# Performance work log

Hardware: AMD Instinct MI355X
Metric: run time of the kernel (lower is better)

## Reference

```python
import math
import jax, jax.numpy as jnp
from jax import lax
import numpy as np

D_MODEL = 2048
BATCH = 2
SEQ = 4096
DEPTH = 4

HEAD_DIM = 64
Q_BLOCK = 128
RMS_EPS = 1e-6
MASK_VALUE = -1e30
ALIBI_MAX_EXP = 8.0
FOX_HEADS = 7
NSA_HEADS = 8
NSA_KV_GROUPS = 2
NSA_CMP_LEN = 32
NSA_CMP_STRIDE = 16
NSA_SEL_BLOCK = 64
NSA_TOP_N = 16
NSA_WINDOW = 512
NSA_FORCE_SCORE = 1e4
DIL_CONFIGS = ((128, 1), (512, 4), (2048, 16))
DIL_HEADS_PER_GROUP = 3
DIL_HEADS = DIL_HEADS_PER_GROUP * len(DIL_CONFIGS)
DIFF_HEADS = 4
DIFF_QK_DIM = 64
DIFF_V_DIM = 2 * DIFF_QK_DIM
MIX_WIDTH = (FOX_HEADS + NSA_HEADS + DIL_HEADS) * HEAD_DIM + DIFF_HEADS * DIFF_V_DIM
D_FF = ((8 * D_MODEL + 3 * 256 - 1) // (3 * 256)) * 256
NSA_KV = NSA_KV_GROUPS * HEAD_DIM
IN_SPLITS = (
    ('fox_q', FOX_HEADS * HEAD_DIM), ('fox_k', FOX_HEADS * HEAD_DIM), ('fox_v', FOX_HEADS * HEAD_DIM), ('fox_f', FOX_HEADS),
    ('nsa_q', NSA_HEADS * HEAD_DIM),
    ('nsa_cmp_k', NSA_KV), ('nsa_cmp_v', NSA_KV), ('nsa_slc_k', NSA_KV), ('nsa_slc_v', NSA_KV), ('nsa_win_k', NSA_KV), ('nsa_win_v', NSA_KV),
    ('nsa_gate', NSA_HEADS * 3),
    ('dil_q', DIL_HEADS * HEAD_DIM), ('dil_k', DIL_HEADS * HEAD_DIM), ('dil_v', DIL_HEADS * HEAD_DIM),
    ('diff_q', DIFF_HEADS * 2 * DIFF_QK_DIM), ('diff_k', DIFF_HEADS * 2 * DIFF_QK_DIM), ('diff_v', DIFF_HEADS * DIFF_V_DIM),
)
N_IN = sum(w for _, w in IN_SPLITS)


def rms_norm(x, gain):
    xf = x.astype(jnp.float32)
    y = xf * lax.rsqrt(jnp.mean(xf * xf, axis=-1, keepdims=True) + RMS_EPS)
    return (y * gain.astype(jnp.float32)).astype(x.dtype)


def masked_softmax(s, mask):
    p = jax.nn.softmax(jnp.where(mask, s, MASK_VALUE), axis=-1)
    return jnp.where(mask, p, 0.0)


def alibi_slopes(n_heads):
    return jnp.asarray(2.0 ** (-ALIBI_MAX_EXP * np.arange(1, n_heads + 1) / n_heads), jnp.float32)


def blocks_to_seq(o):
    o = jnp.moveaxis(o, 0, 1)
    return o.reshape(o.shape[0], o.shape[1] * o.shape[2], *o.shape[3:])


def fox_attention(q, k, v, f_logit, f_bias):
    B, S, H, dh = q.shape
    scale = dh ** -0.5
    log_f = jax.nn.log_sigmoid(f_logit.astype(jnp.float32) + f_bias.astype(jnp.float32))
    cum = jnp.cumsum(log_f, axis=1).transpose(0, 2, 1)
    pos = jnp.arange(S)

    def block(i):
        qs = i * Q_BLOCK
        tq = qs + jnp.arange(Q_BLOCK)
        qb = lax.dynamic_slice_in_dim(q, qs, Q_BLOCK, 1)
        cq = lax.dynamic_slice_in_dim(cum, qs, Q_BLOCK, 2)
        s = jnp.einsum('bqhd,bkhd->bhqk', qb, k).astype(jnp.float32) * scale
        s = s + cq[..., None] - cum[:, :, None, :]
        p = jax.nn.softmax(jnp.where(pos[None, :] <= tq[:, None], s, MASK_VALUE), axis=-1)
        return jnp.einsum('bhqk,bkhd->bqhd', p.astype(v.dtype), v)

    o = blocks_to_seq(lax.map(block, jnp.arange(S // Q_BLOCK)))
    return o.reshape(B, S, H * dh)


def cmp_to_sel_matrix(n_cmp, n_sel):
    a = NSA_SEL_BLOCK // NSA_CMP_STRIDE
    b = NSA_CMP_LEN // NSA_CMP_STRIDE
    j = np.arange(n_sel)[:, None, None]
    idx = a * j + np.arange(a)[None, :, None] - np.arange(b)[None, None, :]
    jj = np.broadcast_to(j, idx.shape)
    ok = (idx >= 0) & (idx < n_cmp)
    m = np.zeros((n_cmp, n_sel), np.float32)
    np.add.at(m, (idx[ok], jj[ok]), 1.0)
    return m


def nsa_attention(q, k_cmp, v_cmp, k_slc, v_slc, k_win, v_win, gate_logit, cmp_w1, cmp_w2, cmp_pos):
    B, S, H, dh = q.shape
    G = k_cmp.shape[2]
    hpg = H // G
    scale = dh ** -0.5
    slopes = alibi_slopes(H).reshape(G, hpg)[None, :, :, None, None]
    ratio = NSA_CMP_LEN // NSA_CMP_STRIDE
    n_chunk = S // NSA_CMP_STRIDE
    n_cmp = n_chunk - ratio + 1
    n_sel = S // NSA_SEL_BLOCK
    n_top = min(NSA_TOP_N, n_sel)

    def compress(t, w1, w2, pos_emb):
        ch = t.reshape(B, n_chunk, NSA_CMP_STRIDE, G, dh)
        blk = jnp.concatenate([ch[:, r:r + n_cmp] for r in range(ratio)], axis=2)
        blk = (blk + pos_emb[:, None, :]).transpose(0, 1, 3, 2, 4).reshape(B, n_cmp, G, NSA_CMP_LEN * dh)
        return jax.nn.gelu(blk @ w1) @ w2

    kc = compress(k_cmp, cmp_w1[0], cmp_w2[0], cmp_pos[0])
    vc = compress(v_cmp, cmp_w1[1], cmp_w2[1], cmp_pos[1])
    cmp_end = jnp.arange(n_cmp) * NSA_CMP_STRIDE + (NSA_CMP_LEN - 1)
    cmp_to_sel = jnp.asarray(cmp_to_sel_matrix(n_cmp, n_sel), jnp.float32)
    k_blocks = k_slc.transpose(0, 2, 1, 3).reshape(B, G, n_sel, NSA_SEL_BLOCK, dh)
    v_blocks = v_slc.transpose(0, 2, 1, 3).reshape(B, G, n_sel, NSA_SEL_BLOCK, dh)
    pad = ((0, 0), (NSA_WINDOW, 0), (0, 0), (0, 0))
    k_win_p = jnp.pad(k_win, pad)
    v_win_p = jnp.pad(v_win, pad)
    gates = jax.nn.sigmoid(gate_logit).reshape(B, S, G, hpg, 3)
    sel_ids = jnp.arange(n_sel)
    win_offsets = jnp.arange(Q_BLOCK + NSA_WINDOW) - NSA_WINDOW
    sel_offsets = jnp.arange(NSA_SEL_BLOCK)

    def block(i):
        qs = i * Q_BLOCK
        tq = qs + jnp.arange(Q_BLOCK)
        qb = lax.dynamic_slice_in_dim(q, qs, Q_BLOCK, 1).reshape(B, Q_BLOCK, G, hpg, dh)
        dist_c = (tq[:, None] - cmp_end[None, :]).astype(jnp.float32)
        s_c = jnp.einsum('bqgjd,bcgd->bgjqc', qb, kc).astype(jnp.float32) * scale - slopes * dist_c
        p_c = masked_softmax(s_c, dist_c >= 0)
        o_c = jnp.einsum('bgjqc,bcgd->bqgjd', p_c.astype(vc.dtype), vc)
        imp = jnp.einsum('bgjqc,cn->bgqn', p_c, cmp_to_sel)
        cur = (tq // NSA_SEL_BLOCK)[:, None]
        forced = (sel_ids == 0) | (sel_ids == cur) | (sel_ids == cur - 1)
        causal = sel_ids * NSA_SEL_BLOCK <= tq[:, None]
        score = jnp.where(causal, jnp.where(forced, NSA_FORCE_SCORE, imp), MASK_VALUE)
        _, top_idx = lax.top_k(score, n_top)
        flat = top_idx.reshape(B, G, Q_BLOCK * n_top)[..., None, None]
        ks = jnp.take_along_axis(k_blocks, flat, axis=2).reshape(B, G, Q_BLOCK, n_top * NSA_SEL_BLOCK, dh)
        vs = jnp.take_along_axis(v_blocks, flat, axis=2).reshape(B, G, Q_BLOCK, n_top * NSA_SEL_BLOCK, dh)
        kpos = (top_idx[..., None] * NSA_SEL_BLOCK + sel_offsets).reshape(B, G, Q_BLOCK, n_top * NSA_SEL_BLOCK)
        dist_s = (tq[:, None] - kpos).astype(jnp.float32)[:, :, None]
        s_s = jnp.einsum('bqgjd,bgqkd->bgjqk', qb, ks).astype(jnp.float32) * scale - slopes * dist_s
        p_s = masked_softmax(s_s, dist_s >= 0)
        o_s = jnp.einsum('bgjqk,bgqkd->bqgjd', p_s.astype(vs.dtype), vs)
        kw = lax.dynamic_slice_in_dim(k_win_p, qs, Q_BLOCK + NSA_WINDOW, 1)
        vw = lax.dynamic_slice_in_dim(v_win_p, qs, Q_BLOCK + NSA_WINDOW, 1)
        kpos_w = qs + win_offsets
        dist_w = tq[:, None] - kpos_w[None, :]
        mask_w = (dist_w >= 0) & (dist_w < NSA_WINDOW) & (kpos_w[None, :] >= 0)
        s_w = jnp.einsum('bqgjd,bkgd->bgjqk', qb, kw).astype(jnp.float32) * scale - slopes * dist_w.astype(jnp.float32)
        p_w = masked_softmax(s_w, mask_w)
        o_w = jnp.einsum('bgjqk,bkgd->bqgjd', p_w.astype(vw.dtype), vw)
        g = lax.dynamic_slice_in_dim(gates, qs, Q_BLOCK, 1)
        return g[..., 0:1] * o_c + g[..., 1:2] * o_s + g[..., 2:3] * o_w

    o = blocks_to_seq(lax.map(block, jnp.arange(S // Q_BLOCK)))
    return o.reshape(B, S, H * dh)


def dilated_attention(q, k, v):
    B, S, H, dh = q.shape
    scale = dh ** -0.5
    slopes = alibi_slopes(H)
    hpg = DIL_HEADS_PER_GROUP
    k_groups = [k[:, :, g * hpg:(g + 1) * hpg] for g in range(len(DIL_CONFIGS))]
    v_groups = [v[:, :, g * hpg:(g + 1) * hpg] for g in range(len(DIL_CONFIGS))]

    def block(i):
        qs = i * Q_BLOCK
        tq = qs + jnp.arange(Q_BLOCK)
        qb = lax.dynamic_slice_in_dim(q, qs, Q_BLOCK, 1)
        outs, lses = [], []
        for g, (window, dilation) in enumerate(DIL_CONFIGS):
            steps = jnp.arange(window // dilation + 1) * dilation
            kidx = tq[:, None] - steps[None, :]
            valid = kidx >= 0
            kidx = jnp.maximum(kidx, 0)
            kg = k_groups[g][:, kidx]
            vg = v_groups[g][:, kidx]
            s = jnp.einsum('bqhd,bqkhd->bhqk', qb[:, :, g * hpg:(g + 1) * hpg], kg).astype(jnp.float32) * scale
            s = s - slopes[g * hpg:(g + 1) * hpg][:, None, None] * steps.astype(jnp.float32)
            s = jnp.where(valid, s, MASK_VALUE)
            lse = jax.nn.logsumexp(s, axis=-1)
            p = jnp.exp(s - lse[..., None])
            outs.append(jnp.einsum('bhqk,bqkhd->bqhd', p.astype(vg.dtype), vg))
            lses.append(lse)
        w = jax.nn.softmax(jnp.stack(lses, axis=0), axis=0).transpose(0, 1, 3, 2)[..., None]
        return jnp.concatenate([o * w[g].astype(o.dtype) for g, o in enumerate(outs)], axis=2)

    o = blocks_to_seq(lax.map(block, jnp.arange(S // Q_BLOCK)))
    return o.reshape(B, S, H * dh)


def diff_attention(q, k, v, lam_vecs, subln_g, lam_init):
    B, S, H, _, dq = q.shape
    dv = v.shape[-1]
    scale = dq ** -0.5
    lv = lam_vecs.astype(jnp.float32)
    lam = jnp.exp(jnp.sum(lv[0] * lv[1])) - jnp.exp(jnp.sum(lv[2] * lv[3])) + lam_init
    slopes = alibi_slopes(H)[None, :, None, None, None]
    pos = jnp.arange(S)

    def block(i):
        qs = i * Q_BLOCK
        tq = qs + jnp.arange(Q_BLOCK)
        qb = lax.dynamic_slice_in_dim(q, qs, Q_BLOCK, 1)
        dist = tq[:, None] - pos[None, :]
        s = jnp.einsum('bqhmd,bkhmd->bhmqk', qb, k).astype(jnp.float32) * scale - slopes * dist.astype(jnp.float32)
        p = jax.nn.softmax(jnp.where(dist >= 0, s, MASK_VALUE), axis=-1)
        a = p[:, :, 0] - lam * p[:, :, 1]
        return jnp.einsum('bhqk,bkhd->bqhd', a.astype(v.dtype), v)

    o = blocks_to_seq(lax.map(block, jnp.arange(S // Q_BLOCK)))
    o = rms_norm(o, subln_g) * (1.0 - lam_init)
    return o.reshape(B, S, H * dv)


def hybrid_mixer(u, w_in, fox_f_bias, cmp_w1, cmp_w2, cmp_pos, diff_lambda, diff_subln_g, diff_lam_init, w_out):
    B, S, _ = u.shape
    proj = u @ w_in
    offsets = [int(o) for o in np.cumsum([w for _, w in IN_SPLITS])[:-1]]
    p = dict(zip([n for n, _ in IN_SPLITS], jnp.split(proj, offsets, axis=-1)))

    def hd(name, *shape):
        return p[name].reshape(B, S, *shape)

    o_fox = fox_attention(hd('fox_q', FOX_HEADS, HEAD_DIM), hd('fox_k', FOX_HEADS, HEAD_DIM),
                          hd('fox_v', FOX_HEADS, HEAD_DIM), p['fox_f'], fox_f_bias)
    o_nsa = nsa_attention(hd('nsa_q', NSA_HEADS, HEAD_DIM),
                          hd('nsa_cmp_k', NSA_KV_GROUPS, HEAD_DIM), hd('nsa_cmp_v', NSA_KV_GROUPS, HEAD_DIM),
                          hd('nsa_slc_k', NSA_KV_GROUPS, HEAD_DIM), hd('nsa_slc_v', NSA_KV_GROUPS, HEAD_DIM),
                          hd('nsa_win_k', NSA_KV_GROUPS, HEAD_DIM), hd('nsa_win_v', NSA_KV_GROUPS, HEAD_DIM),
                          hd('nsa_gate', NSA_HEADS, 3), cmp_w1, cmp_w2, cmp_pos)
    o_dil = dilated_attention(hd('dil_q', DIL_HEADS, HEAD_DIM), hd('dil_k', DIL_HEADS, HEAD_DIM),
                              hd('dil_v', DIL_HEADS, HEAD_DIM))
    o_diff = diff_attention(hd('diff_q', DIFF_HEADS, 2, DIFF_QK_DIM), hd('diff_k', DIFF_HEADS, 2, DIFF_QK_DIM),
                            hd('diff_v', DIFF_HEADS, DIFF_V_DIM), diff_lambda, diff_subln_g, diff_lam_init)
    o = jnp.concatenate([o_fox, o_nsa, o_dil, o_diff], axis=-1)
    return o @ w_out


def swiglu(u, w_gate, w_up, w_down):
    return (jax.nn.silu(u @ w_gate) * (u @ w_up)) @ w_down


def setup_inputs(seed: int = 0) -> dict:
    key = jax.random.key(seed)
    ks = jax.random.split(key, 18)
    D = D_MODEL

    def nrm(k, shape, scale):
        return jax.random.normal(k, shape, jnp.float32) * scale

    return {
        'x': nrm(ks[0], (BATCH, SEQ, D), 1.0),
        'c': nrm(ks[1], (BATCH, D), 1.0),
        'ada_w': nrm(ks[2], (DEPTH, D, 6 * D), 0.5 * D ** -0.5),
        'ada_b': nrm(ks[3], (DEPTH, 6 * D), 0.02),
        'norm_mix_g': 1.0 + nrm(ks[4], (DEPTH, D), 0.02),
        'norm_ffn_g': 1.0 + nrm(ks[5], (DEPTH, D), 0.02),
        'w_in': nrm(ks[6], (DEPTH, D, N_IN), D ** -0.5),
        'fox_f_bias': 3.0 + nrm(ks[7], (DEPTH, FOX_HEADS), 0.5),
        'nsa_cmp_w1': nrm(ks[8], (DEPTH, 2, NSA_CMP_LEN * HEAD_DIM, HEAD_DIM), (NSA_CMP_LEN * HEAD_DIM) ** -0.5),
        'nsa_cmp_w2': nrm(ks[9], (DEPTH, 2, HEAD_DIM, HEAD_DIM), 1.5 * HEAD_DIM ** -0.5),
        'nsa_cmp_pos': nrm(ks[10], (DEPTH, 2, NSA_CMP_LEN, HEAD_DIM), 0.1),
        'diff_lambda': nrm(ks[11], (DEPTH, 4, DIFF_QK_DIM), 0.1),
        'diff_subln_g': 1.0 + nrm(ks[12], (DEPTH, DIFF_V_DIM), 0.02),
        'w_out': nrm(ks[13], (DEPTH, MIX_WIDTH, D), MIX_WIDTH ** -0.5),
        'ffn_w_gate': nrm(ks[14], (DEPTH, D, D_FF), D ** -0.5),
        'ffn_w_up': nrm(ks[15], (DEPTH, D, D_FF), D ** -0.5),
        'ffn_w_down': nrm(ks[16], (DEPTH, D_FF, D), D_FF ** -0.5),
        'final_norm_g': 1.0 + nrm(ks[17], (D,), 0.02),
    }


def reference(x, c, ada_w, ada_b, norm_mix_g, norm_ffn_g, w_in, fox_f_bias, nsa_cmp_w1, nsa_cmp_w2,
              nsa_cmp_pos, diff_lambda, diff_subln_g, w_out, ffn_w_gate, ffn_w_up, ffn_w_down, final_norm_g):
    c_act = jax.nn.silu(c)
    h = x
    for layer in range(DEPTH):
        mod = c_act @ ada_w[layer] + ada_b[layer]
        sh1, sc1, g1, sh2, sc2, g2 = [m[:, None, :] for m in jnp.split(mod, 6, axis=-1)]
        lam_init = 0.8 - 0.6 * math.exp(-0.3 * layer)
        u = rms_norm(h, norm_mix_g[layer]) * (1.0 + sc1) + sh1
        h = h + g1 * hybrid_mixer(u, w_in[layer], fox_f_bias[layer], nsa_cmp_w1[layer], nsa_cmp_w2[layer],
                                  nsa_cmp_pos[layer], diff_lambda[layer], diff_subln_g[layer], lam_init, w_out[layer])
        u = rms_norm(h, norm_ffn_g[layer]) * (1.0 + sc2) + sh2
        h = h + g2 * swiglu(u, ffn_w_gate[layer], ffn_w_up[layer], ffn_w_down[layer])
    return rms_norm(h, final_norm_g)
```

## Files before the change

kernel.hip:

```cpp
#include <hip/hip_runtime.h>
#include <cstdio>
#include <cstdint>
namespace pg8 {
#define PG8_LAS __attribute__((address_space(3)))
typedef unsigned short bf16_t;
typedef short bf16x8 __attribute__((ext_vector_type(8)));
typedef float f32x4 __attribute__((ext_vector_type(4)));
typedef unsigned u32x4 __attribute__((ext_vector_type(4)));
constexpr int BM = 256, BK = 64, HALF = 128, HTB = HALF * BK * 2  , STAGE_BYTES = 8 * HTB, NXCD = 8, WGM = 8;

__host__ __device__ __forceinline__ int lds_byte(int r, int c) { const int st = (r >> 4) * 2 + (c >> 5), rr = r & 15, cc = c & 31, ob = rr * 64 + cc * 2; return st * 1024 + (ob ^ (((ob >> 9) & 1) << 5)); }
__host__ __device__ __forceinline__ void stage_rc(int b, int& R, int& C) { const int st = b / 1024, sb = b % 1024, swz = sb ^ (((sb >> 9) & 1) << 5); R = (st >> 1) * 16 + swz / 64; C = (st & 1) * 32 + (swz % 64) / 2; }
__host__ __device__ __forceinline__ int perm32(int rho) { const int n = rho >> 4, i = rho & 15; return 8 * (i >> 2) + 4 * n + (i & 3); }

struct Unit { int pm, pn; };
struct Gemm { const bf16_t* A; const bf16_t* Bt; int M, N, K; };

struct StaticOrder {
    int nM, nN, nwg, G, c;
    __host__ __device__ void init(int M, int N, int G_, int c_) { nM = M / BM; nN = N / BM; nwg = nM * nN; G = G_; c = c_; }
    __host__ __device__ bool next(int i, Unit& u) const {
        const long L = (long)i * G + c; if (L >= nwg) return false;
        int wgid = (int)L; { const int q = nwg / NXCD, r = nwg % NXCD, xcd = wgid % NXCD, off = wgid / NXCD; wgid = (xcd < r ? xcd * (q + 1) : r * (q + 1) + (xcd - r) * q) + off; }
        const int nig = WGM * nN, gid = wgid / nig, fm = gid * WGM, gsz = (nM - fm) < WGM ? (nM - fm) : WGM;
        u.pm = fm + ((wgid % nig) % gsz); u.pn = (wgid % nig) / gsz; return true;
    }
    __device__ __forceinline__ void a_ready(const Unit&) const {}
    __device__ __forceinline__ void done(const Unit&) const {}
};
__device__ __forceinline__ unsigned cvt_pk_bf16(float lo, float hi) { unsigned r; asm volatile("v_cvt_pk_bf16_f32 %0, %1, %2" : "=v"(r) : "v"(lo), "v"(hi)); return r; }
struct EpiBf16 {
    static constexpr bool PERM = true, AFTER_DRAIN = false;
    bf16_t* O; int ldc;
    __device__ __forceinline__ void operator()(const f32x4 (&acc)[2][2][4][2], const Unit& u, int wr, int wc, int fr, int fq) const {
        const int row0 = u.pm * BM + wr * 64 + fr; const int col0 = u.pn * BM + wc * 32 + 8 * fq;
#pragma unroll
        for (int ai = 0; ai < 2; ++ai)
#pragma unroll
            for (int m = 0; m < 4; ++m) { bf16_t* rowp = O + (size_t)(row0 + ai * HALF + m * 16) * ldc + col0;
#pragma unroll
                for (int bj = 0; bj < 2; ++bj) { const f32x4 v0 = acc[ai][bj][m][0], v1 = acc[ai][bj][m][1];
                    u32x4 w; w.x = cvt_pk_bf16(v0[0], v0[1]); w.y = cvt_pk_bf16(v0[2], v0[3]); w.z = cvt_pk_bf16(v1[0], v1[1]); w.w = cvt_pk_bf16(v1[2], v1[3]);
                    *(u32x4*)(rowp + bj * HALF) = w; } }
    }
};
__device__ __forceinline__ float silu_mul(float g, float u) { return g / (1.0f + __expf(-g)) * u; }
struct EpiSwiglu {
    static constexpr bool PERM = true, AFTER_DRAIN = false;
    bf16_t* O; int ldc;
    __device__ __forceinline__ void operator()(const f32x4 (&acc)[2][2][4][2], const Unit& u, int wr, int wc, int fr, int fq) const {
        const int row0 = u.pm * BM + wr * 64 + fr; const int col0 = u.pn * HALF + wc * 32 + 8 * fq;
#pragma unroll
        for (int ai = 0; ai < 2; ++ai)
#pragma unroll
            for (int m = 0; m < 4; ++m) { bf16_t* rowp = O + (size_t)(row0 + ai * HALF + m * 16) * ldc + col0;
                const f32x4 g0 = acc[ai][0][m][0], g1 = acc[ai][0][m][1], u0 = acc[ai][1][m][0], u1 = acc[ai][1][m][1];
                u32x4 w; w.x = cvt_pk_bf16(silu_mul(g0[0], u0[0]), silu_mul(g0[1], u0[1])); w.y = cvt_pk_bf16(silu_mul(g0[2], u0[2]), silu_mul(g0[3], u0[3]));
                w.z = cvt_pk_bf16(silu_mul(g1[0], u1[0]), silu_mul(g1[1], u1[1])); w.w = cvt_pk_bf16(silu_mul(g1[2], u1[2]), silu_mul(g1[3], u1[3]));
                *(u32x4*)rowp = w; }
    }
};
struct EpiResid {
    static constexpr bool PERM = false, AFTER_DRAIN = false;
    const float* base; float* out; int ldc; const float* gate; int gstride;
    __device__ __forceinline__ void operator()(const f32x4 (&acc)[2][2][4][2], const Unit& u, int wr, int wc, int fr, int fq) const {
        const int col0 = u.pn * BM + wc * 32 + 4 * fq;
        const float* gp = gate + (size_t)((u.pm * BM) >> 12) * gstride + col0;
        f32x4 gv[2][2];
#pragma unroll
        for (int bj = 0; bj < 2; ++bj)
#pragma unroll
            for (int n = 0; n < 2; ++n) gv[bj][n] = *(const f32x4*)(gp + bj * HALF + n * 16);
#pragma unroll
        for (int ai = 0; ai < 2; ++ai)
#pragma unroll
            for (int m2 = 0; m2 < 2; ++m2) { f32x4 bs[2][2][2];
#pragma unroll
                for (int mm = 0; mm < 2; ++mm) { const size_t off = (size_t)(u.pm * BM + ai * HALF + wr * 64 + (2 * m2 + mm) * 16 + fr) * ldc + col0;
#pragma unroll
                    for (int bj = 0; bj < 2; ++bj)
#pragma unroll
                        for (int n = 0; n < 2; ++n) bs[mm][bj][n] = *(const f32x4*)(base + off + bj * HALF + n * 16); }
#pragma unroll
                for (int mm = 0; mm < 2; ++mm) { const size_t off = (size_t)(u.pm * BM + ai * HALF + wr * 64 + (2 * m2 + mm) * 16 + fr) * ldc + col0;
#pragma unroll
                    for (int bj = 0; bj < 2; ++bj)
#pragma unroll
                        for (int n = 0; n < 2; ++n) *(f32x4*)(out + off + bj * HALF + n * 16) = bs[mm][bj][n] + gv[bj][n] * acc[ai][bj][2 * m2 + mm][n]; }
                asm volatile("" ::: "memory"); }
    }
};

struct EpiResidB {
    static constexpr bool PERM = true, AFTER_DRAIN = false;
    const void* base; bf16_t* out; int ldc; const float* gate; int gstride; int base_f32;
    __device__ __forceinline__ void operator()(const f32x4 (&acc)[2][2][4][2], const Unit& u, int wr, int wc, int fr, int fq) const {
        const int row0 = u.pm * BM + wr * 64 + fr; const int col0 = u.pn * BM + wc * 32 + 8 * fq;
        const float* gp = gate + (size_t)((u.pm * BM) >> 12) * gstride + col0;
        f32x4 gv[2][2];
#pragma unroll
        for (int bj = 0; bj < 2; ++bj)
#pragma unroll
            for (int n = 0; n < 2; ++n) gv[bj][n] = *(const f32x4*)(gp + bj * HALF + n * 4);
        if (base_f32) { const float* bp = (const float*)base;
#pragma unroll
            for (int ai = 0; ai < 2; ++ai)
#pragma unroll
                for (int m2 = 0; m2 < 2; ++m2) { f32x4 bs[2][2][2];
#pragma unroll
                    for (int mm = 0; mm < 2; ++mm) { const size_t off = (size_t)(row0 + ai * HALF + (2 * m2 + mm) * 16) * ldc + col0;
#pragma unroll
                        for (int bj = 0; bj < 2; ++bj)
#pragma unroll
                            for (int n = 0; n < 2; ++n) bs[mm][bj][n] = *(const f32x4*)(bp + off + bj * HALF + n * 4); }
#pragma unroll
                    for (int mm = 0; mm < 2; ++mm) { const size_t off = (size_t)(row0 + ai * HALF + (2 * m2 + mm) * 16) * ldc + col0;
#pragma unroll
                        for (int bj = 0; bj < 2; ++bj) { const f32x4 v0 = bs[mm][bj][0] + gv[bj][0] * acc[ai][bj][2 * m2 + mm][0], v1 = bs[mm][bj][1] + gv[bj][1] * acc[ai][bj][2 * m2 + mm][1];
                            u32x4 w; w.x = cvt_pk_bf16(v0[0], v0[1]); w.y = cvt_pk_bf16(v0[2], v0[3]); w.z = cvt_pk_bf16(v1[0], v1[1]); w.w = cvt_pk_bf16(v1[2], v1[3]);
                            *(u32x4*)(out + off + bj * HALF) = w; } }
                    asm volatile("" ::: "memory"); }
        } else { const bf16_t* bp = (const bf16_t*)base;
#pragma unroll
            for (int ai = 0; ai < 2; ++ai) { u32x4 bs[4][2];
#pragma unroll
                for (int m = 0; m < 4; ++m) { const size_t off = (size_t)(row0 + ai * HALF + m * 16) * ldc + col0;
#pragma unroll
                    for (int bj = 0; bj < 2; ++bj) bs[m][bj] = *(const u32x4*)(bp + off + bj * HALF); }
#pragma unroll
                for (int m = 0; m < 4; ++m) { const size_t off = (size_t)(row0 + ai * HALF + m * 16) * ldc + col0;
#pragma unroll
                    for (int bj = 0; bj < 2; ++bj) { const u32x4 r = bs[m][bj]; const f32x4 a0 = acc[ai][bj][m][0], a1 = acc[ai][bj][m][1];
                        u32x4 w;
                        w.x = cvt_pk_bf16(__builtin_bit_cast(float, r.x << 16) + gv[bj][0][0] * a0[0], __builtin_bit_cast(float, r.x & 0xffff0000u) + gv[bj][0][1] * a0[1]);
                        w.y = cvt_pk_bf16(__builtin_bit_cast(float, r.y << 16) + gv[bj][0][2] * a0[2], __builtin_bit_cast(float, r.y & 0xffff0000u) + gv[bj][0][3] * a0[3]);
                        w.z = cvt_pk_bf16(__builtin_bit_cast(float, r.z << 16) + gv[bj][1][0] * a1[0], __builtin_bit_cast(float, r.z & 0xffff0000u) + gv[bj][1][1] * a1[1]);
                        w.w = cvt_pk_bf16(__builtin_bit_cast(float, r.w << 16) + gv[bj][1][2] * a1[2], __builtin_bit_cast(float, r.w & 0xffff0000u) + gv[bj][1][3] * a1[3]);
                        *(u32x4*)(out + off + bj * HALF) = w; } }
                asm volatile("" ::: "memory"); }
        }
    }
};
template <class Epi, class Sched, bool ALIGN_EPI = false, bool SP2 = false>
__device__ __forceinline__ void gemm_phase(PG8_LAS unsigned char* lds, const Gemm g, const Sched& S, const Epi& E) {
    int tid = threadIdx.x; asm volatile("" : "+v"(tid));
    const int wid = __builtin_amdgcn_readfirstlane(tid >> 6), lane = tid & 63, wr = wid >> 2, wc = wid & 3, fr = lane & 15, fq = lane >> 4;
    const int K = g.K, nt = K / BK;
    unsigned voffA[2], voffB[2];
#pragma unroll
    for (int i = 0; i < 2; ++i) { int R, C; stage_rc(tid * 16 + i * 8192, R, C); const int Rb = Epi::PERM ? ((R & ~31) + perm32(R & 31)) : R;
        voffA[i] = (unsigned)(R * K + C) * 2u; voffB[i] = (unsigned)(Rb * K + C) * 2u; }
    const size_t kstep = (size_t)(BK * 2);
    const size_t hstep = (size_t)HALF * K * 2;
    const size_t tstep = 2 * hstep;
    const unsigned ldsw = (unsigned)wid * 1024u;
    const int aoff = lds_byte(wr * 64 + fr, fq * 8), boff = lds_byte(wc * 32 + fr, fq * 8);
#define PG8_SA(b, h) (((b) * 2 + (h)) * HTB)
#define PG8_SB(b, h) ((4 + (b) * 2 + (h)) * HTB)
#define PG8_STAGE(bufoff, gbase, voff) do { _Pragma("unroll") for (int _i = 0; _i < 2; ++_i) \
        __builtin_amdgcn_global_load_lds((const unsigned*)((const char*)(gbase) + (voff)[_i]), (PG8_LAS unsigned*)(lds + (bufoff) + ldsw + _i * 8192), 16, 0, 0); } while (0)
#define PG8_LDA(dst, b, h) do { _Pragma("unroll") for (int m = 0; m < 4; ++m) _Pragma("unroll") for (int k = 0; k < 2; ++k) dst[m][k] = *(const PG8_LAS bf16x8*)(lds + PG8_SA(b, h) + aoff + m * 2048 + k * 1024); } while (0)
#define PG8_LDB(dst, b, h) do { _Pragma("unroll") for (int n = 0; n < 2; ++n) _Pragma("unroll") for (int k = 0; k < 2; ++k) dst[n][k] = *(const PG8_LAS bf16x8*)(lds + PG8_SB(b, h) + boff + n * 2048 + k * 1024); } while (0)
#define PG8_MMA(ai, bj, At, Bt) do { __builtin_amdgcn_s_setprio(1); _Pragma("unroll") for (int m = 0; m < 4; ++m) _Pragma("unroll") for (int n = 0; n < 2; ++n) _Pragma("unroll") for (int k = 0; k < 2; ++k) \
        acc[ai][bj][m][n] = __builtin_amdgcn_mfma_f32_16x16x32_bf16(Bt[n][k], At[m][k], acc[ai][bj][m][n], 0, 0, 0); __builtin_amdgcn_s_setprio(0); } while (0)
#define PG8_WAIT_V(n) asm volatile("s_waitcnt vmcnt(" #n ")" ::: "memory")
#define PG8_WAIT_L(n) asm volatile("s_waitcnt lgkmcnt(" #n ")" ::: "memory")
#define PG8_BAR __builtin_amdgcn_s_barrier()
#define PG8_SCHED __builtin_amdgcn_sched_barrier(0)
    Unit cur, nxt; int ui = 0;
    if (!S.next(0, cur)) return;
    f32x4 acc[2][2][4][2];
#pragma unroll
    for (int a = 0; a < 2; ++a)
#pragma unroll
        for (int b = 0; b < 2; ++b)
#pragma unroll
            for (int m = 0; m < 4; ++m)
#pragma unroll
                for (int n = 0; n < 2; ++n) acc[a][b][m][n] = (f32x4){0.f, 0.f, 0.f, 0.f};
    bf16x8 At[4][2], B0[2][2], B1[2][2];
    const char* cA = (const char*)g.A + (size_t)cur.pm * tstep; const char* cB = (const char*)g.Bt + (size_t)cur.pn * tstep;
    S.a_ready(cur);
    if constexpr (SP2) {
        PG8_STAGE(PG8_SB(0, 0), cB, voffB); PG8_STAGE(PG8_SB(0, 1), cB + hstep, voffB); PG8_STAGE(PG8_SA(0, 0), cA, voffA); PG8_STAGE(PG8_SA(0, 1), cA + hstep, voffA);
        if (wr == 1) PG8_BAR;
        PG8_WAIT_V(2); PG8_BAR;
        PG8_STAGE(PG8_SB(1, 0), cB + kstep, voffB); PG8_STAGE(PG8_SA(1, 0), cA + kstep, voffA); PG8_STAGE(PG8_SB(1, 1), cB + hstep + kstep, voffB);
        PG8_WAIT_V(6); PG8_BAR;
    } else {
        PG8_STAGE(PG8_SB(0, 0), cB, voffB); PG8_STAGE(PG8_SA(0, 0), cA, voffA); PG8_STAGE(PG8_SB(0, 1), cB + hstep, voffB); PG8_STAGE(PG8_SA(0, 1), cA + hstep, voffA);
        if (wr == 1) PG8_BAR;
        PG8_WAIT_V(4); PG8_BAR;
        PG8_STAGE(PG8_SB(1, 0), cB + kstep, voffB); PG8_STAGE(PG8_SA(1, 0), cA + kstep, voffA); PG8_STAGE(PG8_SB(1, 1), cB + hstep + kstep, voffB);
        PG8_WAIT_V(6); PG8_BAR;
    }
    for (;;) {
        const bool has_next = S.next(ui + 1, nxt);
        const char* nA = has_next ? (const char*)g.A + (size_t)nxt.pm * tstep : cA; const char* nB = has_next ? (const char*)g.Bt + (size_t)nxt.pn * tstep : cB;
        for (int t = 0; t < nt; t += 2) {
            const bool last = (t == nt - 2);
            const char* a1 = cA + (size_t)(t + 1) * kstep;
            const char* a2 = last ? nA : cA + (size_t)(t + 2) * kstep; const char* b2 = last ? nB : cB + (size_t)(t + 2) * kstep;
            const char* a3 = a2 + kstep; const char* b3 = b2 + kstep;
            if (last && has_next) S.a_ready(nxt);
            if constexpr (SP2) {
            PG8_LDB(B0, 0, 0); PG8_LDB(B1, 0, 1); PG8_SCHED; PG8_LDA(At, 0, 0); PG8_STAGE(PG8_SA(1, 1), a1 + hstep, voffA);
            PG8_WAIT_V(8); PG8_WAIT_L(0); PG8_BAR; PG8_MMA(0, 0, At, B0); PG8_MMA(0, 1, At, B1); PG8_BAR; PG8_SCHED;
            PG8_LDA(At, 0, 1); PG8_STAGE(PG8_SB(0, 0), b2, voffB); PG8_STAGE(PG8_SB(0, 1), b2 + hstep, voffB); PG8_STAGE(PG8_SA(0, 0), a2, voffA);
            PG8_WAIT_V(8); PG8_WAIT_L(0); PG8_BAR; PG8_MMA(1, 0, At, B0); PG8_MMA(1, 1, At, B1); PG8_BAR; PG8_SCHED;
            PG8_LDB(B0, 1, 0); PG8_LDB(B1, 1, 1); PG8_SCHED; PG8_LDA(At, 1, 0); PG8_STAGE(PG8_SA(0, 1), a2 + hstep, voffA);
            PG8_WAIT_V(8); PG8_WAIT_L(0); PG8_BAR; PG8_MMA(0, 0, At, B0); PG8_MMA(0, 1, At, B1); PG8_BAR; PG8_SCHED;
            PG8_LDA(At, 1, 1); PG8_STAGE(PG8_SB(1, 0), b3, voffB); PG8_STAGE(PG8_SB(1, 1), b3 + hstep, voffB); PG8_STAGE(PG8_SA(1, 0), a3, voffA);
            PG8_WAIT_V(8); PG8_WAIT_L(0); PG8_BAR; PG8_MMA(1, 0, At, B0); PG8_MMA(1, 1, At, B1); PG8_BAR; PG8_SCHED;
            } else {
            PG8_LDB(B0, 0, 0); PG8_SCHED; PG8_LDA(At, 0, 0); PG8_STAGE(PG8_SA(1, 1), a1 + hstep, voffA);
            PG8_WAIT_L(8); PG8_BAR; PG8_WAIT_L(0); PG8_MMA(0, 0, At, B0); PG8_BAR; PG8_SCHED;
            PG8_LDB(B1, 0, 1); PG8_STAGE(PG8_SB(0, 0), b2, voffB);
            PG8_BAR; PG8_WAIT_L(0); PG8_MMA(0, 1, At, B1); PG8_BAR;
            PG8_LDA(At, 0, 1); PG8_STAGE(PG8_SA(0, 0), a2, voffA);
            PG8_BAR; PG8_WAIT_L(0); PG8_MMA(1, 0, At, B0); PG8_BAR; PG8_SCHED;
            PG8_STAGE(PG8_SB(0, 1), b2 + hstep, voffB);
            PG8_WAIT_V(6); PG8_BAR; PG8_MMA(1, 1, At, B1); PG8_BAR;
            PG8_LDB(B0, 1, 0); PG8_SCHED; PG8_LDA(At, 1, 0); PG8_STAGE(PG8_SA(0, 1), a2 + hstep, voffA);
            PG8_WAIT_L(8); PG8_BAR; PG8_WAIT_L(0); PG8_MMA(0, 0, At, B0); PG8_BAR; PG8_SCHED;
            PG8_LDB(B1, 1, 1); PG8_STAGE(PG8_SB(1, 0), b3, voffB);
            PG8_BAR; PG8_WAIT_L(0); PG8_MMA(0, 1, At, B1); PG8_BAR;
            PG8_LDA(At, 1, 1); PG8_STAGE(PG8_SA(1, 0), a3, voffA);
            PG8_BAR; PG8_WAIT_L(0); PG8_MMA(1, 0, At, B0); PG8_BAR; PG8_SCHED;
            PG8_STAGE(PG8_SB(1, 1), b3 + hstep, voffB);
            PG8_WAIT_V(6); PG8_BAR; PG8_MMA(1, 1, At, B1); PG8_BAR;
            }
        }
        if constexpr (ALIGN_EPI) { if (wr == 0) PG8_BAR; }
        if constexpr (!Epi::AFTER_DRAIN) { E(acc, cur, wr, wc, fr, fq); S.done(cur); }
        if (!has_next) break;
#pragma unroll
        for (int a = 0; a < 2; ++a)
#pragma unroll
            for (int b = 0; b < 2; ++b)
#pragma unroll
                for (int m = 0; m < 4; ++m)
#pragma unroll
                    for (int n = 0; n < 2; ++n) acc[a][b][m][n] = (f32x4){0.f, 0.f, 0.f, 0.f};
        cur = nxt; cA = nA; cB = nB; ++ui;
        if constexpr (ALIGN_EPI) { if (wr == 1) PG8_BAR; }
    }
    PG8_WAIT_V(0);
    if constexpr (!ALIGN_EPI) { if (wr == 0) PG8_BAR; }
    PG8_BAR;
    if constexpr (Epi::AFTER_DRAIN) { E.fused(acc, cur, wr, wc, fr, fq, lds, wid, lane); S.done(cur); }
#undef PG8_SA
#undef PG8_SB
#undef PG8_STAGE
#undef PG8_LDA
#undef PG8_LDB
#undef PG8_MMA
#undef PG8_WAIT_V
#undef PG8_WAIT_L
#undef PG8_BAR
#undef PG8_SCHED
}
}

constexpr int BATCH = 2, SEQ = 4096, DM = 2048, DEPTH = 4, M = BATCH * SEQ;
constexpr int NIN = 5919, NINP = 6144, DFF = 5632, NGU = 2 * DFF, NADA = 6 * DM;
constexpr int C_FOXQ = 0, C_FOXK = 448, C_FOXV = 896, C_NSAQ = 1344, C_CMPK = 1856, C_CMPV = 1984, C_SLCK = 2112, C_SLCV = 2240, C_WINK = 2368, C_WINV = 2496,
              C_DILQ = 2624, C_DILK = 3200, C_DILV = 3776, C_DIFQ = 4352, C_DIFK = 4864, C_DIFV = 5376, C_FOXF = 5888, C_GATE = 5896;
constexpr int O_FOX = 0, O_NSA = 448, O_DIL = 960, O_DIF = 1536;
constexpr size_t MiB = 1u << 20;
constexpr size_t WS_CTL = 0, CTL_ZERO_BYTES = 1 * MiB;
constexpr size_t WS_MOD = 1 * MiB;
constexpr size_t WS_CUM = 2 * MiB;
constexpr size_t WS_KC = 3 * MiB;
constexpr size_t WS_VCB = 3 * MiB + 512 * 1024;
constexpr size_t WS_SEL = 4 * MiB;
constexpr size_t WS_W1T = 5 * MiB;
constexpr size_t WS_W2T = 7 * MiB;
constexpr size_t WS_PW1 = 7 * MiB + 64 * 1024;
constexpr size_t WS_U = 8 * MiB;
constexpr size_t WS_O = 40 * MiB;
constexpr size_t WS_H = 72 * MiB;
constexpr size_t WS_PROJ = 136 * MiB;
constexpr size_t WS_ACT = 232 * MiB;
constexpr size_t WS_W = 320 * MiB;
constexpr size_t W_IN = 0, W_OUT = 24 * MiB, W_GU = 32 * MiB, W_D = 76 * MiB, W_LAYER = 98 * MiB;
constexpr size_t WS_VTB = WS_W + DEPTH * W_LAYER;
constexpr size_t WS_STASH = WS_VTB + 28 * MiB;
constexpr size_t WS_END = WS_STASH + 64 * MiB;
static_assert((size_t)NINP * DM * 2 == 24 * MiB && (size_t)NGU * DM * 2 == 44 * MiB && (size_t)DM * DFF * 2 == 22 * MiB, "weight copy sizes");
constexpr int CW_BAR = 4096;
constexpr int CW_WQ = 16384;
constexpr int RING_BYTES = 131072, LDSCTL_OFF = RING_BYTES, MISC_OFF = LDSCTL_OFF + 320, LDS_BYTES = 147456;
constexpr int NWAVES = 8;
constexpr int NPL = 9, NPH = 2 + DEPTH * NPL;
#ifndef N_LAUNCH_MODE
#define N_LAUNCH_MODE 0
#endif

#define GAS __attribute__((address_space(1)))
#define LAS __attribute__((address_space(3)))
typedef unsigned short bf16;
typedef unsigned v4u __attribute__((ext_vector_type(4)));
typedef unsigned v2u __attribute__((ext_vector_type(2)));
typedef float f32x4 __attribute__((ext_vector_type(4)));
typedef GAS unsigned gu32;
#define RLX_AGENT __ATOMIC_RELAXED, __HIP_MEMORY_SCOPE_AGENT
#define LDS_WAIT() asm volatile("s_waitcnt lgkmcnt(0)" ::: "memory")
#define VM_WAIT() asm volatile("s_waitcnt vmcnt(0)" ::: "memory")
__device__ __forceinline__ unsigned f2bf(float f) { unsigned u = __builtin_bit_cast(unsigned, f); return (u + 0x7fffu + ((u >> 16) & 1u)) >> 16; }
__device__ __forceinline__ unsigned pk2(float lo, float hi) { return f2bf(lo) | (f2bf(hi) << 16); }
__device__ __forceinline__ float bf2f(bf16 x) { return __builtin_bit_cast(float, (unsigned)x << 16); }
__device__ __forceinline__ float lo16(unsigned w) { return __builtin_bit_cast(float, w << 16); }
__device__ __forceinline__ float hi16(unsigned w) { return __builtin_bit_cast(float, w & 0xffff0000u); }
template <int K> __device__ __forceinline__ int lx_i(int v) { static_assert(K >= 1 && K < 32, ""); return __builtin_amdgcn_ds_swizzle(v, (K << 10) | 0x1f); }
template <int K> __device__ __forceinline__ float lx(float v) { return __builtin_bit_cast(float, lx_i<K>(__builtin_bit_cast(int, v))); }
__device__ __forceinline__ void half_swap(unsigned u, unsigned& a, unsigned& b) { unsigned u2 = u; asm volatile("" : "+v"(u2)); const auto r = __builtin_amdgcn_permlane32_swap(u, u2, false, false); a = r[0]; b = r[1]; }
__device__ __forceinline__ float half_sum(float v) { unsigned a, b; half_swap(__builtin_bit_cast(unsigned, v), a, b); return __builtin_bit_cast(float, a) + __builtin_bit_cast(float, b); }
__device__ __forceinline__ float half_max(float v) { unsigned a, b; half_swap(__builtin_bit_cast(unsigned, v), a, b); return fmaxf(__builtin_bit_cast(float, a), __builtin_bit_cast(float, b)); }
__device__ __forceinline__ unsigned half_or(unsigned u) { unsigned a, b; half_swap(u, a, b); return a | b; }
__device__ __forceinline__ float half_other(float v, int hh  ) { unsigned a, b; half_swap(__builtin_bit_cast(unsigned, v), a, b); return __builtin_bit_cast(float, hh ? a : b); }

#define XB_TMO      128
#define XB_XCNT(j)  (256  + 64 * (j))
#define XB_XSUB(j)  (1280 + 64 * (j))
#define XB_XGEN(j)  (2304 + 64 * (j))
#define XB_TOP      3328
#define XB_TOPGEN   3392
#define XCD_BAR_WORDS 3456
#define XB_SPIN_CAP (1u << 18)

__device__ __forceinline__ unsigned xb_ld(unsigned* p)              { return __hip_atomic_load(p, __ATOMIC_RELAXED, __HIP_MEMORY_SCOPE_AGENT); }
__device__ __forceinline__ unsigned xb_add(unsigned* p, unsigned v) { return __hip_atomic_fetch_add(p, v, __ATOMIC_RELAXED, __HIP_MEMORY_SCOPE_AGENT); }
__device__ __forceinline__ unsigned xb_xcc_id() { return (unsigned)__builtin_amdgcn_s_getreg((3 << 11) | 20) & 0xFu; }
#define XB_SPIN(cond, bar) do { unsigned _sp = 0; while (cond) { __builtin_amdgcn_s_sleep(1); \
    if ((++_sp & 255u) == 0u) { if (xb_ld(&(bar)[XB_TMO])) break; if (_sp > XB_SPIN_CAP) { atomicAdd(&(bar)[XB_TMO], 1u); break; } } } } while (0)

struct XcdBarrier {
    unsigned* bar; unsigned x;
    volatile LAS unsigned* st;
};

__device__ __forceinline__ XcdBarrier xcd_barrier_post(unsigned* bar, volatile LAS unsigned* st) {
    XcdBarrier b; b.bar = bar; b.x = xb_xcc_id(); b.st = st;
    if (threadIdx.x == 0) (void)xb_add(&bar[XB_XCNT(b.x)], 1u);
    return b;
}
__device__ __forceinline__ void xcd_barrier_complete(unsigned* bar, unsigned x, unsigned& nloc, unsigned& nx) {
    const unsigned G = gridDim.x * gridDim.y * gridDim.z;
    unsigned sum, cnt, mine, sp = 0u;
    for (;;) {
        sum = 0u; cnt = 0u; mine = 0u;
#pragma unroll
        for (unsigned j = 0; j < 16; ++j) { const unsigned c = xb_ld(&bar[XB_XCNT(j)]); sum += c; cnt += (c > 0u) ? 1u : 0u; mine = (j == x) ? c : mine; }
        if (sum == G) break;
        __builtin_amdgcn_s_sleep(1);
        if ((++sp & 255u) == 0u) { if (xb_ld(&bar[XB_TMO])) break; if (sp > XB_SPIN_CAP) { atomicAdd(&bar[XB_TMO], 1u); break; } }
    }
    nloc = mine > 0u ? mine : 1u; nx = cnt > 0u ? cnt : 1u;
}

__device__ __forceinline__ void xcd_barrier(const XcdBarrier& b) {
    asm volatile("s_waitcnt vmcnt(0)" ::: "memory");
    __syncthreads();
    if (threadIdx.x == 0) {
        unsigned* bar = b.bar;
        __builtin_amdgcn_s_waitcnt(0);
        unsigned nloc = b.st[0], nx = b.st[1];
        if (nloc == 0u) { xcd_barrier_complete(bar, b.x, nloc, nx); b.st[0] = nloc; b.st[1] = nx; }
        const unsigned old = xb_add(&bar[XB_XSUB(b.x)], 1u);
        const unsigned gen = old / nloc;
        if (old + 1u == (gen + 1u) * nloc) {
            __builtin_amdgcn_fence(__ATOMIC_RELEASE, "agent");
            asm volatile("s_waitcnt vmcnt(0)" ::: "memory");
            const unsigned og = xb_add(&bar[XB_TOP], 1u);
            const unsigned tg = og / nx;
            if (og + 1u == (tg + 1u) * nx) xb_add(&bar[XB_TOPGEN], 1u);
            else XB_SPIN(xb_ld(&bar[XB_TOPGEN]) == tg, bar);
            __builtin_amdgcn_fence(__ATOMIC_ACQUIRE, "agent");
            xb_add(&bar[XB_XGEN(b.x)], 1u);
            asm volatile("s_waitcnt vmcnt(0)" ::: "memory");
        } else {
            XB_SPIN(xb_ld(&bar[XB_XGEN(b.x)]) == gen, bar);
            __builtin_amdgcn_fence(__ATOMIC_ACQUIRE, "agent");
            asm volatile("s_waitcnt vmcnt(0)" ::: "memory");
        }
    }
    __syncthreads();
}

__device__ __forceinline__ float wave_sum(float v) { v += lx<1>(v); v += lx<2>(v); v += lx<4>(v); v += lx<8>(v); v += lx<16>(v); return half_sum(v); }
__device__ __forceinline__ float wave_max(float v) { v = fmaxf(v, lx<1>(v)); v = fmaxf(v, lx<2>(v)); v = fmaxf(v, lx<4>(v)); v = fmaxf(v, lx<8>(v)); v = fmaxf(v, lx<16>(v)); return half_max(v); }
__device__ __forceinline__ void load_row64(const bf16* p, float (&q)[64]) {
#pragma unroll
    for (int c = 0; c < 8; ++c) { const v4u w = ((const v4u*)p)[c];
        q[8 * c + 0] = lo16(w.x); q[8 * c + 1] = hi16(w.x); q[8 * c + 2] = lo16(w.y); q[8 * c + 3] = hi16(w.y);
        q[8 * c + 4] = lo16(w.z); q[8 * c + 5] = hi16(w.z); q[8 * c + 6] = lo16(w.w); q[8 * c + 7] = hi16(w.w); }
}
__device__ __forceinline__ float dot64(const float (&q)[64], const bf16* p) {
    float a0 = 0.f, a1 = 0.f, a2 = 0.f, a3 = 0.f;
#pragma unroll
    for (int c = 0; c < 8; ++c) { const v4u w = ((const v4u*)p)[c];
        a0 = fmaf(q[8 * c + 0], lo16(w.x), a0); a1 = fmaf(q[8 * c + 1], hi16(w.x), a1); a2 = fmaf(q[8 * c + 2], lo16(w.y), a2); a3 = fmaf(q[8 * c + 3], hi16(w.y), a3);
        a0 = fmaf(q[8 * c + 4], lo16(w.z), a0); a1 = fmaf(q[8 * c + 5], hi16(w.z), a1); a2 = fmaf(q[8 * c + 6], lo16(w.w), a2); a3 = fmaf(q[8 * c + 7], hi16(w.w), a3);
        if ((c & 3) == 3) asm volatile("" ::: "memory"); }
    return (a0 + a1) + (a2 + a3);
}
template <int N8> __device__ __forceinline__ void att_update(float sc, bool valid, const bf16* vrow, float& m, float& l, float (&o)[8 * N8]) {
    if (valid) {
        if (sc > m) { const float corr = __expf(m - sc); l *= corr;
#pragma unroll
            for (int d = 0; d < 8 * N8; ++d) o[d] *= corr;
            m = sc; }
        const float p = __expf(sc - m); l += p;
#pragma unroll
        for (int c = 0; c < N8; ++c) { const v4u w = ((const v4u*)vrow)[c];
            o[8 * c + 0] = fmaf(p, lo16(w.x), o[8 * c + 0]); o[8 * c + 1] = fmaf(p, hi16(w.x), o[8 * c + 1]); o[8 * c + 2] = fmaf(p, lo16(w.y), o[8 * c + 2]); o[8 * c + 3] = fmaf(p, hi16(w.y), o[8 * c + 3]);
            o[8 * c + 4] = fmaf(p, lo16(w.z), o[8 * c + 4]); o[8 * c + 5] = fmaf(p, hi16(w.z), o[8 * c + 5]); o[8 * c + 6] = fmaf(p, lo16(w.w), o[8 * c + 6]); o[8 * c + 7] = fmaf(p, hi16(w.w), o[8 * c + 7]);
            if ((c & 3) == 3) asm volatile("" ::: "memory"); }
    }
}
template <int N8> __device__ __forceinline__ void store_row(bf16* p, const float (&o)[8 * N8], float s) {
#pragma unroll
    for (int c = 0; c < N8; ++c) { v4u w; w.x = pk2(o[8 * c + 0] * s, o[8 * c + 1] * s); w.y = pk2(o[8 * c + 2] * s, o[8 * c + 3] * s); w.z = pk2(o[8 * c + 4] * s, o[8 * c + 5] * s); w.w = pk2(o[8 * c + 6] * s, o[8 * c + 7] * s);
        ((v4u*)p)[c] = w; }
}
__device__ __forceinline__ float log_sigmoid(float x) { return fminf(x, 0.f) - log1pf(__expf(-fabsf(x))); }
__device__ __forceinline__ float sigmoidf_(float x) { return 1.f / (1.f + __expf(-x)); }
__device__ __forceinline__ float gelu_tanh(float x) { const float u = 0.7978845608028654f * (x + 0.044715f * x * x * x); return 0.5f * x * (1.f + tanhf(u)); }

__device__ __forceinline__ void tr_item(const float* W, int K, int N, int srccol, bf16* WT, int destrow0, int k0, LAS float* scr, int lane) {
#pragma unroll 8
    for (int i = 0; i < 32; ++i) { const int kk = 2 * i + (lane >> 5); scr[kk * 33 + (lane & 31)] = srccol >= 0 ? W[(size_t)(k0 + kk) * N + srccol] : 0.f; }
    LDS_WAIT(); asm volatile("" ::: "memory");
    const int c = lane & 7;
#pragma unroll
    for (int j = 0; j < 4; ++j) { const int n = (lane >> 3) + 8 * j; const LAS float* s = scr + (8 * c) * 33 + n;
        v4u o; o.x = pk2(s[0 * 33], s[1 * 33]); o.y = pk2(s[2 * 33], s[3 * 33]); o.z = pk2(s[4 * 33], s[5 * 33]); o.w = pk2(s[6 * 33], s[7 * 33]);
        *(v4u*)(WT + (size_t)(destrow0 + n) * K + k0 + 8 * c) = o; }
    LDS_WAIT(); asm volatile("" ::: "memory");
}
__device__ __forceinline__ int src_col_in(int n) {
    if (n < 1344) return n;
    if (n < 2624) return n + 7;
    if (n < 5888) return n + 31;
    if (n < 5895) return n - 5888 + 1344;
    if (n >= 5896 && n < 5920) return n - 5896 + 2631;
    return -1;
}
__device__ __forceinline__ void tr64_item(const float* W, int K, int N, int srccol, bf16* WT, int destrow0  , int k0, LAS unsigned char* scr, int lane) {
    const float* src = W + (size_t)k0 * N + (srccol >= 0 ? srccol : 0);
#pragma unroll
    for (int h = 0; h < 2; ++h) { float v[32];
#pragma unroll
        for (int i = 0; i < 32; ++i) v[i] = srccol >= 0 ? src[(size_t)(32 * h + i) * N] : 0.f;
#pragma unroll
        for (int c = 0; c < 4; ++c) { v4u o; o.x = pk2(v[8 * c], v[8 * c + 1]); o.y = pk2(v[8 * c + 2], v[8 * c + 3]); o.z = pk2(v[8 * c + 4], v[8 * c + 5]); o.w = pk2(v[8 * c + 6], v[8 * c + 7]);
            *(LAS v4u*)(scr + lane * 128 + (((4 * h + c) ^ (lane & 7)) << 4)) = o; } }
    LDS_WAIT(); asm volatile("" ::: "memory");
    const int r = lane >> 3, c = lane & 7;
#pragma unroll
    for (int j = 0; j < 8; ++j) { const int n = r + 8 * j; const v4u o = *(const LAS v4u*)(scr + n * 128 + ((c ^ (n & 7)) << 4));
        *(v4u*)(WT + (size_t)(destrow0 + n) * K + k0 + 8 * c) = o; }
    LDS_WAIT(); asm volatile("" ::: "memory");
}
constexpr int I_IN = (DM / 64) * (NINP / 64), I_OUT = (DM / 64) * (DM / 64), I_GU = (DM / 64) * (NGU / 64), I_D = (DFF / 64) * (DM / 64), I_LAYER = I_IN + I_OUT + I_GU + I_D;
__device__ __forceinline__ void conv_item(const float* w_in, const float* w_out, const float* w_gate, const float* w_up, const float* w_down, unsigned char* ws, int layer, int r, LAS unsigned char* scr, int lane) {
    {
        unsigned char* wl = ws + WS_W + (size_t)layer * W_LAYER;
        if (r < I_IN) { const int nblk = NINP / 64, kb = r / nblk, nb = r % nblk;
            tr64_item(w_in + (size_t)layer * DM * NIN, DM, NIN, src_col_in(nb * 64 + lane), (bf16*)(wl + W_IN), nb * 64, kb * 64, scr, lane); return; }
        r -= I_IN;
        if (r < I_OUT) { const int nblk = DM / 64, kb = r / nblk, nb = r % nblk;
            tr64_item(w_out + (size_t)layer * DM * DM, DM, DM, nb * 64 + lane, (bf16*)(wl + W_OUT), nb * 64, kb * 64, scr, lane); return; }
        r -= I_OUT;
        if (r < I_GU) { const int nblk = NGU / 64, kb = r / nblk, nb = r % nblk, n0 = nb * 64, pn = n0 >> 8, w0 = n0 & 255;
            const float* W = (w0 < 128 ? w_gate : w_up) + (size_t)layer * DM * DFF;
            tr64_item(W, DM, DFF, pn * 128 + (w0 & 127) + lane, (bf16*)(wl + W_GU), n0, kb * 64, scr, lane); return; }
        r -= I_GU;
        { const int nblk = DM / 64, kb = r / nblk, nb = r % nblk;
            tr64_item(w_down + (size_t)layer * DFF * DM, DFF, DM, nb * 64 + lane, (bf16*)(wl + W_D), nb * 64, kb * 64, scr, lane); }
    }
}
__device__ __forceinline__ void p0_weights(const float* w_in, const float* w_out, const float* w_gate, const float* w_up, const float* w_down, unsigned char* ws, LAS unsigned char* scr, int gw, int NGW, int lane) {
    for (int it = gw; it < I_LAYER; it += NGW) conv_item(w_in, w_out, w_gate, w_up, w_down, ws, 0, it, scr, lane);
}
__device__ __forceinline__ void p0_mod(const float* c, const float* ada_w, const float* ada_b, float* MOD, LAS unsigned char* lds, int bid, int G, int tid, int wave, int lane) {
    LAS float* cact = (LAS float*)lds;
    LAS f32x4* red = (LAS f32x4*)(lds + 16384);
    for (int i = tid; i < BATCH * DM; i += NWAVES * 64) { const float x = c[i]; cact[i] = x / (1.f + __expf(-x)); }
    __syncthreads();
    for (int it = bid; it < DEPTH * (NADA / 192); it += G) {
        const int layer = it / (NADA / 192), cg = it % (NADA / 192);
        f32x4 a0 = {0.f, 0.f, 0.f, 0.f}, a1 = {0.f, 0.f, 0.f, 0.f};
        if (lane < 48) { const float* wp = ada_w + (size_t)layer * DM * NADA + cg * 192 + lane * 4;
#pragma unroll 16
            for (int k = wave * 256; k < wave * 256 + 256; ++k) { const f32x4 w = *(const f32x4*)(wp + (size_t)k * NADA); a0 += cact[k] * w; a1 += cact[DM + k] * w; }
            red[(wave * 2 + 0) * 48 + lane] = a0; red[(wave * 2 + 1) * 48 + lane] = a1; }
        __syncthreads();
        if (tid < 2 * 192) { const int b = tid / 192, cc = tid % 192; float s = 0.f;
#pragma unroll
            for (int w = 0; w < 8; ++w) s += ((LAS float*)red)[((w * 2 + b) * 48 + (cc >> 2)) * 4 + (cc & 3)];
            MOD[(size_t)(layer * BATCH + b) * NADA + cg * 192 + cc] = s + ada_b[(size_t)layer * NADA + cg * 192 + cc]; }
        __syncthreads();
    }
}
__device__ __forceinline__ void p0_cmpw(const float* w1, const float* w2, const float* pos, unsigned char* ws, LAS unsigned char* lds, int gw, int NGW, int bid, int G, int wave, int lane) {
    LAS float* scr = (LAS float*)(lds + wave * 16384);
    for (int it = gw; it < DEPTH * 2 * 64 + DEPTH * 2 * 2; it += NGW) {
        if (it < DEPTH * 2 * 64) { const int lk = it >> 6, r = it & 63, kb = r >> 1, nb = r & 1;
            tr_item(w1 + (size_t)lk * 2048 * 64, 2048, 64, nb * 32 + (lane & 31), (bf16*)(ws + WS_W1T) + (size_t)lk * 64 * 2048, nb * 32, kb * 64, scr, lane); }
        else { const int r = it - DEPTH * 2 * 64, lk = r >> 1, nb = r & 1;
            tr_item(w2 + (size_t)lk * 64 * 64, 64, 64, nb * 32 + (lane & 31), (bf16*)(ws + WS_W2T) + (size_t)lk * 64 * 64, nb * 32, 0, scr, lane); }
    }
    __syncthreads();
    LAS float* red = (LAS float*)(lds + 12288);
    for (int it = bid; it < DEPTH * 2; it += G) {
        const float* W = w1 + (size_t)it * 2048 * 64 + lane; const float* P = pos + (size_t)it * 2048; float a = 0.f;
#pragma unroll 8
        for (int k = wave * 256; k < wave * 256 + 256; ++k) a = fmaf(P[k], W[(size_t)k * 64], a);
        red[wave * 64 + lane] = a;
        __syncthreads();
        if (wave == 0) { float s = 0.f;
#pragma unroll
            for (int w = 0; w < 8; ++w) s += red[w * 64 + lane];
            ((float*)(ws + WS_PW1))[it * 64 + lane] = s; }
        __syncthreads();
    }
}
__device__ __forceinline__ void norm_mod_rows(const float* src, const float* gain, const float* sh, const float* sc, bf16* dst, int gw, int NGW, int lane) {
    f32x4 cur[8], nxt[8], A[8], B[8]; int cb = -1;
    if (gw < M) { const GAS f32x4* xr = (const GAS f32x4*)(src + (size_t)gw * DM) + lane;
#pragma unroll
        for (int j = 0; j < 8; ++j) cur[j] = xr[64 * j]; }
#pragma unroll 1
    for (int m = gw; m < M; m += NGW) { const int b = m >> 12; const int mn = m + NGW < M ? m + NGW : m;
        { const GAS f32x4* xr = (const GAS f32x4*)(src + (size_t)mn * DM) + lane;
#pragma unroll
            for (int j = 0; j < 8; ++j) nxt[j] = xr[64 * j]; }
        if (b != cb) { cb = b;
#pragma unroll
            for (int j = 0; j < 8; ++j) { const int col = 4 * (64 * j + lane);
                const f32x4 g4 = *(const GAS f32x4*)(gain + col), s4 = *(const GAS f32x4*)(sc + (size_t)b * NADA + col); A[j] = g4 * (1.f + s4); B[j] = *(const GAS f32x4*)(sh + (size_t)b * NADA + col); } }
        __builtin_amdgcn_sched_barrier(0);
        float ss = 0.f;
#pragma unroll
        for (int j = 0; j < 8; ++j) ss += (cur[j].x * cur[j].x + cur[j].y * cur[j].y) + (cur[j].z * cur[j].z + cur[j].w * cur[j].w);
        const float rstd = rsqrtf(wave_sum(ss) * (1.f / DM) + 1e-6f);
        v2u* o8 = (v2u*)(dst + (size_t)m * DM) + lane;
#pragma unroll
        for (int j = 0; j < 8; ++j) { const f32x4 y = cur[j] * rstd * A[j] + B[j]; v2u w; w.x = pk2(y.x, y.y); w.y = pk2(y.z, y.w); o8[64 * j] = w; }
#pragma unroll
        for (int j = 0; j < 8; ++j) cur[j] = nxt[j];
    }
}
__device__ __forceinline__ void norm_mod_rows_b(const bf16* src, const float* gain, const float* sh, const float* sc, bf16* dst, int gw, int NGW, int lane) {
    v4u cur[4], nxt[4]; f32x4 A[8], B[8]; int cb = -1;
    if (gw < M) { const GAS v4u* xr = (const GAS v4u*)(src + (size_t)gw * DM) + lane;
#pragma unroll
        for (int j = 0; j < 4; ++j) cur[j] = xr[64 * j]; }
#pragma unroll 1
    for (int m = gw; m < M; m += NGW) { const int b = m >> 12; const int mn = m + NGW < M ? m + NGW : m;
        { const GAS v4u* xr = (const GAS v4u*)(src + (size_t)mn * DM) + lane;
#pragma unroll
            for (int j = 0; j < 4; ++j) nxt[j] = xr[64 * j]; }
        if (b != cb) { cb = b;
#pragma unroll
            for (int j = 0; j < 4; ++j)
#pragma unroll
                for (int h = 0; h < 2; ++h) { const int col = 8 * (64 * j + lane) + 4 * h;
                    const f32x4 g4 = *(const GAS f32x4*)(gain + col), s4 = *(const GAS f32x4*)(sc + (size_t)b * NADA + col); A[2 * j + h] = g4 * (1.f + s4); B[2 * j + h] = *(const GAS f32x4*)(sh + (size_t)b * NADA + col); } }
        __builtin_amdgcn_sched_barrier(0);
        f32x4 x[8];
#pragma unroll
        for (int j = 0; j < 4; ++j) { x[2 * j] = (f32x4){lo16(cur[j].x), hi16(cur[j].x), lo16(cur[j].y), hi16(cur[j].y)}; x[2 * j + 1] = (f32x4){lo16(cur[j].z), hi16(cur[j].z), lo16(cur[j].w), hi16(cur[j].w)}; }
        float ss = 0.f;
#pragma unroll
        for (int j = 0; j < 8; ++j) ss += (x[j].x * x[j].x + x[j].y * x[j].y) + (x[j].z * x[j].z + x[j].w * x[j].w);
        const float rstd = rsqrtf(wave_sum(ss) * (1.f / DM) + 1e-6f);
        v4u* o16 = (v4u*)(dst + (size_t)m * DM) + lane;
#pragma unroll
        for (int j = 0; j < 4; ++j) { const f32x4 y0 = x[2 * j] * rstd * A[2 * j] + B[2 * j], y1 = x[2 * j + 1] * rstd * A[2 * j + 1] + B[2 * j + 1];
            v4u w; w.x = pk2(y0.x, y0.y); w.y = pk2(y0.z, y0.w); w.z = pk2(y1.x, y1.y); w.w = pk2(y1.z, y1.w); o16[64 * j] = w; }
#pragma unroll
        for (int j = 0; j < 4; ++j) cur[j] = nxt[j];
    }
}
__device__ __forceinline__ void norm_final_rows(const bf16* src, const float* gain, float* dst, int gw, int NGW, int lane) {
    for (int m = gw; m < M; m += NGW) {
        const v4u* xr = (const v4u*)(src + (size_t)m * DM) + lane; f32x4 v[8]; float ss = 0.f;
#pragma unroll
        for (int j = 0; j < 4; ++j) { const v4u c = xr[64 * j]; v[2 * j] = (f32x4){lo16(c.x), hi16(c.x), lo16(c.y), hi16(c.y)}; v[2 * j + 1] = (f32x4){lo16(c.z), hi16(c.z), lo16(c.w), hi16(c.w)}; }
#pragma unroll
        for (int j = 0; j < 8; ++j) ss += (v[j].x * v[j].x + v[j].y * v[j].y) + (v[j].z * v[j].z + v[j].w * v[j].w);
        const float rstd = rsqrtf(wave_sum(ss) * (1.f / DM) + 1e-6f);
        float* o = dst + (size_t)m * DM;
#pragma unroll
        for (int j = 0; j < 4; ++j)
#pragma unroll
            for (int h = 0; h < 2; ++h) { const int col = 8 * (64 * j + lane) + 4 * h; const f32x4 g4 = *(const f32x4*)(gain + col); *(f32x4*)(o + col) = v[2 * j + h] * rstd * g4; }
    }
}
__device__ __forceinline__ void fox_cum_block(const bf16* PROJ, const float* fbias, float* CUM, int ci, LAS unsigned char* lds, int wave, int lane) {
    const int b = ci / 7, h = ci % 7; const float bias = fbias[h];
    const bf16* fp = PROJ + ((size_t)b * SEQ + 512 * wave + lane) * NINP + C_FOXF + h; float* cp = CUM + (size_t)(b * 7 + h) * SEQ + 512 * wave + lane;
    float x[8], vals[8]; float carry = 0.f;
#pragma unroll
    for (int u = 0; u < 8; ++u) x[u] = bf2f(fp[(size_t)(64 * u) * NINP]);
#pragma unroll
    for (int u = 0; u < 8; ++u) { float v = log_sigmoid(x[u] + bias);
#pragma unroll
        for (int o = 1; o < 64; o <<= 1) { const float y = __builtin_bit_cast(float, __builtin_amdgcn_ds_bpermute((lane - o) << 2, __builtin_bit_cast(int, v))); if (lane >= o) v += y; }
        v += carry; vals[u] = v; carry = __builtin_bit_cast(float, __builtin_amdgcn_readlane(__builtin_bit_cast(int, v), 63)); }
    LAS float* tot = (LAS float*)lds;
    if (lane == 0) tot[wave] = carry;
    __syncthreads();
    float prefix = 0.f;
    for (int w = 0; w < wave; ++w) prefix += tot[w];
#pragma unroll
    for (int u = 0; u < 8; ++u) cp[64 * u] = (vals[u] + prefix) * -8.f;
    __syncthreads();
}
__device__ __forceinline__ void nsa_select(const bf16* PROJ, const bf16* KC, unsigned long long* SEL, int gw, int NGW, int lane) {
    for (int it = gw; it < BATCH * 2 * SEQ; it += NGW) {
        const int b = it >> 13, g = (it >> 12) & 1, t = it & 4095; const size_t row = (size_t)b * SEQ + t;
        int ncv = t >= 31 ? ((t - 31) >> 4) + 1 : 0; ncv = ncv > 255 ? 255 : ncv;
        float pg[4] = {0.f, 0.f, 0.f, 0.f};
        const bf16* kcb = KC + (size_t)((0 * BATCH + b) * 2 + g) * 256 * 64;
        if (ncv > 0) {
#pragma unroll 1
            for (int jh = 0; jh < 4; ++jh) { const int h = 4 * g + jh; const float slope = exp2f(-(float)(h + 1));
                const v4u* qp = (const v4u*)(PROJ + row * NINP + C_NSAQ + h * 64);
                float s[4] = {0.f, 0.f, 0.f, 0.f}; float mx = -1e30f;
                const int cl = 4 * lane + 3 < 255 ? 4 * lane + 3 : 254;
#pragma unroll 1
                for (int ch = 0; ch < 8; ++ch) { const v4u qw = qp[ch];
#pragma unroll
                    for (int i = 0; i < 4; ++i) { const int cc = i < 3 ? 4 * lane + i : cl; const v4u w = ((const v4u*)(kcb + (size_t)cc * 64))[ch];
                        s[i] += lo16(qw.x) * lo16(w.x) + hi16(qw.x) * hi16(w.x) + lo16(qw.y) * lo16(w.y) + hi16(qw.y) * hi16(w.y) + lo16(qw.z) * lo16(w.z) + hi16(qw.z) * hi16(w.z) + lo16(qw.w) * lo16(w.w) + hi16(qw.w) * hi16(w.w); } }
#pragma unroll
                for (int i = 0; i < 4; ++i) { const int c = 4 * lane + i; const float d = s[i] * 0.125f - slope * (float)(t - 16 * c - 31); s[i] = c < ncv ? d : -1e30f; mx = fmaxf(mx, s[i]); }
                mx = wave_max(mx); float sum = 0.f;
#pragma unroll
                for (int i = 0; i < 4; ++i) { s[i] = (4 * lane + i) < ncv ? __expf(s[i] - mx) : 0.f; sum += s[i]; }
                sum = wave_sum(sum); const float inv = 1.f / sum;
#pragma unroll
                for (int i = 0; i < 4; ++i) pg[i] += s[i] * inv;
            }
        }
        float pm1 = __shfl_up(pg[3], 1); if (lane == 0) pm1 = 0.f;
        const float imp = pm1 + 2.f * (pg[0] + pg[1] + pg[2]) + pg[3];
        const bool causal = 64 * lane <= t; const int cur = t >> 6; const bool forced = lane == 0 || lane == cur || lane == cur - 1;
        const float score = causal ? (forced ? 1e4f : imp) : -1e30f;
        int rank = 0;
#pragma unroll 1
        for (int i0 = 0; i0 < 64; i0 += 8) {
#pragma unroll
            for (int ij = 0; ij < 8; ++ij) { const int i = i0 + ij; const float v = __shfl(score, i); rank += (v > score || (v == score && i < lane)) ? 1 : 0; } }
        const unsigned long long mask = __ballot(rank < 16 && causal);
        if (lane == 0) SEL[(size_t)(b * 2 + g) * SEQ + t] = mask;
    }
}
__device__ __forceinline__ void fox_item(const bf16* PROJ, const float* CUM, bf16* O, int bh, int chunk, int lane) {
    const int b = bh / 7, h = bh % 7, half = lane & 1, t = chunk * 32 + (lane >> 1), tmax = chunk * 32 + 31; const size_t row = (size_t)b * SEQ + t;
    float q[64]; load_row64(PROJ + row * NINP + C_FOXQ + h * 64, q);
    const float* cum = CUM + (size_t)(b * 7 + h) * SEQ; const float cq = cum[t];
    float m = -1e30f, l = 0.f, o[32];
#pragma unroll
    for (int d = 0; d < 32; ++d) o[d] = 0.f;
    const bf16* kb = PROJ + (size_t)b * SEQ * NINP + C_FOXK + h * 64; const bf16* vb = PROJ + (size_t)b * SEQ * NINP + C_FOXV + h * 64 + half * 32;
    for (int s = 0; s <= tmax; ++s) { const float sc = dot64(q, kb + (size_t)s * NINP) * 0.125f + cq - cum[s]; att_update<4>(sc, s <= t, vb + (size_t)s * NINP, m, l, o); }
    store_row<4>(O + row * DM + O_FOX + h * 64 + half * 32, o, 1.f / l);
}
__device__ __forceinline__ void nsa_item(const bf16* PROJ, const bf16* KC, const unsigned long long* SEL, bf16* O, int bh, int chunk, int lane) {
    const int b = bh >> 3, h = bh & 7, g = h >> 2, half = lane & 1, t0 = chunk * 32, t = t0 + (lane >> 1), tmax = t0 + 31; const size_t row = (size_t)b * SEQ + t;
    const float slope = exp2f(-(float)(h + 1));
    float q[64]; load_row64(PROJ + row * NINP + C_NSAQ + h * 64, q);
    const float g0 = sigmoidf_(bf2f(PROJ[row * NINP + C_GATE + h * 3 + 0])), g1 = sigmoidf_(bf2f(PROJ[row * NINP + C_GATE + h * 3 + 1])), g2 = sigmoidf_(bf2f(PROJ[row * NINP + C_GATE + h * 3 + 2]));
    float res[32], o[32]; float m, l;
#pragma unroll
    for (int d = 0; d < 32; ++d) res[d] = 0.f;
    {
        int ncv = t >= 31 ? ((t - 31) >> 4) + 1 : 0; ncv = ncv > 255 ? 255 : ncv;
        int ncm = tmax >= 31 ? ((tmax - 31) >> 4) + 1 : 0; ncm = ncm > 255 ? 255 : ncm;
        const bf16* kc = KC + (size_t)((0 * BATCH + b) * 2 + g) * 256 * 64; const bf16* vc = KC + (size_t)((1 * BATCH + b) * 2 + g) * 256 * 64 + half * 32;
        m = -1e30f; l = 0.f;
#pragma unroll
        for (int d = 0; d < 32; ++d) o[d] = 0.f;
        for (int c = 0; c < ncm; ++c) { const float sc = dot64(q, kc + (size_t)c * 64) * 0.125f - slope * (float)(t - 16 * c - 31); att_update<4>(sc, c < ncv, vc + (size_t)c * 64, m, l, o); }
        const float w = l > 0.f ? g0 / l : 0.f;
#pragma unroll
        for (int d = 0; d < 32; ++d) res[d] = fmaf(w, o[d], res[d]);
    }
    {
        const unsigned long long mask = SEL[(size_t)(b * 2 + g) * SEQ + t];
        const bf16* kb = PROJ + (size_t)b * SEQ * NINP + C_SLCK + g * 64; const bf16* vb = PROJ + (size_t)b * SEQ * NINP + C_SLCV + g * 64 + half * 32;
        m = -1e30f; l = 0.f;
#pragma unroll
        for (int d = 0; d < 32; ++d) o[d] = 0.f;
        for (int jb = 0; jb <= (tmax >> 6); ++jb) { const bool bit = (mask >> jb) & 1ull; if (!__any(bit ? 1 : 0)) continue;
            for (int s = 64 * jb; s < 64 * jb + 64; ++s) { const float sc = dot64(q, kb + (size_t)s * NINP) * 0.125f - slope * (float)(t - s); att_update<4>(sc, bit && s <= t, vb + (size_t)s * NINP, m, l, o); } }
        const float w = l > 0.f ? g1 / l : 0.f;
#pragma unroll
        for (int d = 0; d < 32; ++d) res[d] = fmaf(w, o[d], res[d]);
    }
    {
        const bf16* kb = PROJ + (size_t)b * SEQ * NINP + C_WINK + g * 64; const bf16* vb = PROJ + (size_t)b * SEQ * NINP + C_WINV + g * 64 + half * 32;
        m = -1e30f; l = 0.f;
#pragma unroll
        for (int d = 0; d < 32; ++d) o[d] = 0.f;
        const int s0 = t0 - 511 > 0 ? t0 - 511 : 0;
        for (int s = s0; s <= tmax; ++s) { const float sc = dot64(q, kb + (size_t)s * NINP) * 0.125f - slope * (float)(t - s); att_update<4>(sc, s <= t && t - s < 512, vb + (size_t)s * NINP, m, l, o); }
        const float w = l > 0.f ? g2 / l : 0.f;
#pragma unroll
        for (int d = 0; d < 32; ++d) res[d] = fmaf(w, o[d], res[d]);
    }
    store_row<4>(O + row * DM + O_NSA + h * 64 + half * 32, res, 1.f);
}
__device__ __forceinline__ void dil_item(const bf16* PROJ, bf16* O, int bj, int chunk, int lane) {
    const int b = bj / 3, j = bj % 3, half = lane & 1, t = chunk * 32 + (lane >> 1); const size_t row = (size_t)b * SEQ + t;
    float lse[3]; float q[64];
#pragma unroll
    for (int g = 0; g < 3; ++g) { const int head = 3 * g + j, dil = g == 0 ? 1 : (g == 1 ? 4 : 16); const float slope = exp2f(-8.f * (float)(head + 1) / 9.f);
        load_row64(PROJ + row * NINP + C_DILQ + head * 64, q);
        const bf16* kb = PROJ + (size_t)b * SEQ * NINP + C_DILK + head * 64;
        float m = -1e30f, l = 0.f;
        for (int k = 0; k <= 128; ++k) { const int s = t - k * dil; const bool valid = s >= 0; const int sc_ = valid ? s : 0;
            const float sc = dot64(q, kb + (size_t)sc_ * NINP) * 0.125f - slope * (float)(k * dil);
            if (valid) { if (sc > m) { l *= __expf(m - sc); m = sc; } l += __expf(sc - m); } }
        lse[g] = m + __logf(l);
    }
    const float mx = fmaxf(lse[0], fmaxf(lse[1], lse[2]));
    const float e0 = __expf(lse[0] - mx), e1 = __expf(lse[1] - mx), e2 = __expf(lse[2] - mx), inv = 1.f / (e0 + e1 + e2);
    float o[32];
#pragma unroll
    for (int g = 0; g < 3; ++g) { const int head = 3 * g + j, dil = g == 0 ? 1 : (g == 1 ? 4 : 16); const float slope = exp2f(-8.f * (float)(head + 1) / 9.f);
        load_row64(PROJ + row * NINP + C_DILQ + head * 64, q);
        const bf16* kb = PROJ + (size_t)b * SEQ * NINP + C_DILK + head * 64; const bf16* vb = PROJ + (size_t)b * SEQ * NINP + C_DILV + head * 64 + half * 32;
#pragma unroll
        for (int d = 0; d < 32; ++d) o[d] = 0.f;
        for (int k = 0; k <= 128; ++k) { const int s = t - k * dil; const bool valid = s >= 0; const int sc_ = valid ? s : 0;
            const float sc = dot64(q, kb + (size_t)sc_ * NINP) * 0.125f - slope * (float)(k * dil);
            if (valid) { const float p = __expf(sc - lse[g]); const bf16* vrow = vb + (size_t)sc_ * NINP;
#pragma unroll
                for (int c = 0; c < 4; ++c) { const v4u w = ((const v4u*)vrow)[c];
                    o[8 * c + 0] = fmaf(p, lo16(w.x), o[8 * c + 0]); o[8 * c + 1] = fmaf(p, hi16(w.x), o[8 * c + 1]); o[8 * c + 2] = fmaf(p, lo16(w.y), o[8 * c + 2]); o[8 * c + 3] = fmaf(p, hi16(w.y), o[8 * c + 3]);
                    o[8 * c + 4] = fmaf(p, lo16(w.z), o[8 * c + 4]); o[8 * c + 5] = fmaf(p, hi16(w.z), o[8 * c + 5]); o[8 * c + 6] = fmaf(p, lo16(w.w), o[8 * c + 6]); o[8 * c + 7] = fmaf(p, hi16(w.w), o[8 * c + 7]); } } }
        const float wg = (g == 0 ? e0 : (g == 1 ? e1 : e2)) * inv;
        store_row<4>(O + row * DM + O_DIL + head * 64 + half * 32, o, wg);
    }
}
__device__ __forceinline__ void dif_item(const bf16* PROJ, bf16* O, float lam, const float* subg, float oscale, int bh, int chunk, int lane) {
    const int b = bh >> 2, h = bh & 3, qi = lane >> 3, mm = (lane >> 2) & 1, qt = lane & 3, t = chunk * 8 + qi, tmax = chunk * 8 + 7; const size_t row = (size_t)b * SEQ + t;
    const float slope = exp2f(-2.f * (float)(h + 1));
    float q[64]; load_row64(PROJ + row * NINP + C_DIFQ + h * 128 + mm * 64, q);
    const bf16* kb = PROJ + (size_t)b * SEQ * NINP + C_DIFK + h * 128 + mm * 64; const bf16* vb = PROJ + (size_t)b * SEQ * NINP + C_DIFV + h * 128 + qt * 32;
    float m = -1e30f, l = 0.f, o[32];
#pragma unroll
    for (int d = 0; d < 32; ++d) o[d] = 0.f;
    for (int s = 0; s <= tmax; ++s) { const float sc = dot64(q, kb + (size_t)s * NINP) * 0.125f - slope * (float)(t - s); att_update<4>(sc, s <= t, vb + (size_t)s * NINP, m, l, o); }
    const float inv = 1.f / l; float ss = 0.f;
#pragma unroll
    for (int d = 0; d < 32; ++d) { const float mine = o[d] * inv; const float other = __shfl_xor(mine, 4); const float r = mm == 0 ? mine - lam * other : other - lam * mine; o[d] = r; ss = fmaf(r, r, ss); }
    ss += __shfl_xor(ss, 1); ss += __shfl_xor(ss, 2);
    const float rs = rsqrtf(ss * (1.f / 128.f) + 1e-6f) * oscale;
#pragma unroll
    for (int d = 0; d < 32; ++d) o[d] *= rs * subg[qt * 32 + d];
    if (mm == 0) store_row<4>(O + row * DM + O_DIF + h * 128 + qt * 32, o, 1.f);
}
constexpr int NI_FOX = BATCH * 7 * 128, NI_DIF = BATCH * 4 * 128, NI_NSA = BATCH * 8 * 128, NI_DIL = BATCH * 3 * 16 * 8, NI_ATT = NI_FOX + NI_DIF + NI_NSA + NI_DIL;

typedef short bf16x8 __attribute__((ext_vector_type(8)));
typedef float f32x16 __attribute__((ext_vector_type(16)));
typedef float f32x2_t __attribute__((ext_vector_type(2)));
typedef __bf16 bf16x2_t __attribute__((ext_vector_type(2)));
__device__ __forceinline__ unsigned cvtpk(float lo, float hi) { f32x2_t v = {lo, hi}; bf16x2_t b = __builtin_convertvector(v, bf16x2_t); return __builtin_bit_cast(unsigned, b); }
#define MFMA32(a, b, c) __builtin_amdgcn_mfma_f32_32x32x16_bf16((a), (b), (c), 0, 0, 0)
__device__ __forceinline__ int fresh_lane() { int l = (int)__builtin_amdgcn_mbcnt_hi(~0u, __builtin_amdgcn_mbcnt_lo(~0u, 0u)); asm volatile("" : "+v"(l)); return l; }
constexpr float LOG2E = 1.4426950408889634f, QK_SCL = 0.125f * 1.4426950408889634f;
constexpr float NEG_BIG = -1e30f;

constexpr int NHS = 28, VTB_KB = SEQ / 32;
__device__ __forceinline__ int hs_col(int hs) { return hs < 7 ? C_FOXV + 64 * hs : hs < 9 ? C_SLCV + 64 * (hs - 7) : hs < 11 ? C_WINV + 64 * (hs - 9) : hs < 20 ? C_DILV + 64 * (hs - 11) : C_DIFV + 64 * (hs - 20); }
__device__ __forceinline__ int hs_dil(int hs) { return (hs >= 14 && hs < 17) ? 4 : ((hs >= 17 && hs < 20) ? 16 : 1); }
__device__ __forceinline__ size_t vtb_off(int b, int hs, int kb) { return ((size_t)(b * NHS + hs) * VTB_KB + kb) * 4096; }
__device__ __forceinline__ int vtb_key_of_pos(int p) { const int s = p >> 4, h = (p >> 3) & 1, j = p & 7; return 16 * s + 8 * (j >> 2) + 4 * h + (j & 3); }
__device__ __forceinline__ void vprep_item(const bf16* PROJ, unsigned char* VTB, int item, LAS unsigned* s32, int lane) {
    const int kb = item % VTB_KB, hs = (item / VTB_KB) % NHS, b = item / (VTB_KB * NHS);
    const int dil = hs_dil(hs), col = hs_col(hs), tk = lane & 31, half = lane >> 5;
    const int pos = kb * 32 + tk, seg = SEQ / dil, token = pos / seg + dil * (pos % seg);
    const v4u* src = (const v4u*)(PROJ + ((size_t)b * SEQ + token) * NINP + col + 32 * half);
#pragma unroll
    for (int i = 0; i < 4; ++i) { const v4u w = src[i]; LAS unsigned* d = s32 + tk * 33 + 16 * half + 4 * i; d[0] = w.x; d[1] = w.y; d[2] = w.z; d[3] = w.w; }
    LDS_WAIT(); asm volatile("" ::: "memory");
    const LAS unsigned short* s16 = (const LAS unsigned short*)s32;
    unsigned out[16];
#pragma unroll
    for (int p = 0; p < 32; p += 2) { const unsigned lo = s16[vtb_key_of_pos(p) * 66 + 32 * half + tk], hi = s16[vtb_key_of_pos(p + 1) * 66 + 32 * half + tk]; out[p >> 1] = lo | (hi << 16); }
    v4u* dst = (v4u*)(VTB + vtb_off(b, hs, kb) + half * 2048 + tk * 64);
#pragma unroll
    for (int i = 0; i < 4; ++i) { v4u w; w.x = out[4 * i]; w.y = out[4 * i + 1]; w.z = out[4 * i + 2]; w.w = out[4 * i + 3]; dst[i] = w; }
    LDS_WAIT(); asm volatile("" ::: "memory");
}
__device__ __forceinline__ void load_qfrag(const bf16* qrow_h  , bf16x8 (&qf)[4]) {
#pragma unroll
    for (int ks = 0; ks < 4; ++ks) qf[ks] = *(const GAS bf16x8*)(qrow_h + 16 * ks);
}
__device__ __forceinline__ void load_k(const bf16* kp, bf16x8 (&kf)[4]) {
#pragma unroll
    for (int ks = 0; ks < 4; ++ks) kf[ks] = *(const GAS bf16x8*)(kp + 16 * ks);
}
template <int NDT> __device__ __forceinline__ void load_v(const unsigned char* vp0, const unsigned char* vp1, bf16x8 (&vf)[2 * NDT]) {
#pragma unroll
    for (int dt = 0; dt < NDT; ++dt) { const unsigned char* vp = (dt < 2 ? vp0 : vp1) + (dt & 1) * 2048; vf[2 * dt] = *(const GAS bf16x8*)vp; vf[2 * dt + 1] = *(const GAS bf16x8*)(vp + 32); }
}
template <int NDT>
__device__ __forceinline__ void store_ot(bf16* orow  , const f32x16 (&o)[NDT], float scale, int hh) {
#pragma unroll
    for (int dt = 0; dt < NDT; ++dt)
#pragma unroll
        for (int g = 0; g < 4; ++g) { v2u w; w.x = cvtpk(o[dt][4 * g] * scale, o[dt][4 * g + 1] * scale); w.y = cvtpk(o[dt][4 * g + 2] * scale, o[dt][4 * g + 3] * scale);
            *(v2u*)(orow + 32 * dt + 8 * g + 4 * hh) = w; }
}
template <int NDT> __device__ __forceinline__ void zero_ot(f32x16 (&o)[NDT]) {
#pragma unroll
    for (int dt = 0; dt < NDT; ++dt)
#pragma unroll
        for (int r = 0; r < 16; ++r) o[dt][r] = 0.f;
}
#define CR(r) (((r) & 3) + 8 * ((r) >> 2))
struct AlibiBase { float g, tadd; int hh; f32x16 cv;
    __device__ __forceinline__ void setup(float g_, int hh_) { g = g_; hh = hh_; asm volatile("" : "+v"(hh_));
#pragma unroll
        for (int r = 0; r < 16; ++r) cv[r] = g_ * (1.f / QK_SCL) * (float)(CR(r) + 4 * hh_); }
    __device__ __forceinline__ void set_base(float qrel  ) { tadd = -g * qrel; }
    __device__ __forceinline__ void fetch(int) {} __device__ __forceinline__ void rotate() {} __device__ __forceinline__ bool lane_on() const { return true; }
    __device__ __forceinline__ const f32x16& c1() const { return cv; } __device__ __forceinline__ const f32x16& c0() const { return cv; } __device__ __forceinline__ void fetch2(int) {} };
struct AlibiCausal : AlibiBase { int tq, t0;
    __device__ __forceinline__ void begin(int k0) { set_base((float)(tq - k0)); }
    __device__ __forceinline__ bool valid(int kk) const { return kk <= tq; }
    __device__ __forceinline__ bool needs_mask(int k0) const { return k0 + 31 > t0; } };
struct WinBias : AlibiBase { int tq, t0;
    __device__ __forceinline__ void begin(int k0) { set_base((float)(tq - k0)); }
    __device__ __forceinline__ bool valid(int kk) const { return kk <= tq && tq - kk < 512; }
    __device__ __forceinline__ bool needs_mask(int k0) const { return k0 + 31 > t0 || t0 + 31 - k0 >= 512; } };
struct SlcBias : AlibiBase { int tq; bool bit;
    __device__ __forceinline__ void begin(int k0) { set_base((float)(tq - k0)); }
    __device__ __forceinline__ bool valid(int kk) const { return bit && kk <= tq; }
    __device__ __forceinline__ bool lane_on() const { return bit; }
    __device__ __forceinline__ bool needs_mask(int) const { return true; } };
struct CmpBias : AlibiBase { int tq, ncv, ncv_min;
    __device__ __forceinline__ void begin(int k0) { set_base((float)(tq - 31 - 16 * k0) * (1.f / 16.f)); }
    __device__ __forceinline__ bool valid(int kk) const { return kk < ncv; }
    __device__ __forceinline__ bool needs_mask(int k0) const { return k0 + 31 >= ncv_min; } };
struct DilBias : AlibiBase { int iq;
    __device__ __forceinline__ void begin(int k0) { set_base((float)(iq - k0)); }
    __device__ __forceinline__ bool valid(int kk) const { return kk <= iq && iq - kk <= 128; }
    __device__ __forceinline__ bool needs_mask(int) const { return true; } };
struct FoxBias { const float* cum2; float tadd; int tq, t0, hh; f32x16 cvA, cvB;
    __device__ __forceinline__ void fetch2(int st) {
#pragma unroll
        for (int g = 0; g < 4; ++g) { const f32x4 a = *(const GAS f32x4*)(cum2 + 64 * st + 32 + 8 * g + 4 * hh), b = *(const GAS f32x4*)(cum2 + 64 * st + 8 * g + 4 * hh);
            cvA[4 * g] = a.x; cvA[4 * g + 1] = a.y; cvA[4 * g + 2] = a.z; cvA[4 * g + 3] = a.w; cvB[4 * g] = b.x; cvB[4 * g + 1] = b.y; cvB[4 * g + 2] = b.z; cvB[4 * g + 3] = b.w; } }
    __device__ __forceinline__ const f32x16& c1() const { return cvA; } __device__ __forceinline__ const f32x16& c0() const { return cvB; }
    __device__ __forceinline__ void begin(int) {} __device__ __forceinline__ bool lane_on() const { return true; }
    __device__ __forceinline__ bool valid(int kk) const { return kk <= tq; }
    __device__ __forceinline__ bool needs_mask(int k0) const { return k0 + 31 > t0; } };
struct CmpSel { float slope2; int tq, ncv;
    __device__ __forceinline__ float operator()(float raw, int kk, int) const { return kk < ncv ? fmaf(raw, QK_SCL, -slope2 * (float)(tq - 16 * kk - 31)) : NEG_BIG; } };

template <int NDT, class F>
__device__ __forceinline__ void softmax_body(f32x16& s, const F& f, int k0, int hh, f32x16 (&o)[NDT], float& m, float& l, bf16x8& pf0, bf16x8& pf1, const int MASK) {
    float mx = NEG_BIG;
    if (MASK == 1) {
#pragma unroll
        for (int r = 0; r < 16; ++r) s[r] = f.valid(k0 + CR(r) + 4 * hh) ? s[r] : NEG_BIG; }
#pragma unroll
    for (int r = 0; r < 16; ++r) mx = fmaxf(mx, s[r]);
    mx = fmaf(mx, QK_SCL, f.tadd);
    const bool on = MASK != 2 || f.lane_on();
    mx = on ? mx : NEG_BIG;
    mx = half_max(mx);
    if (__ballot(mx > m) != 0ull) { const float mn = fmaxf(m, mx), alpha = __builtin_amdgcn_exp2f(m - mn); m = mn; l *= alpha;
#pragma unroll
        for (int dt = 0; dt < NDT; ++dt) o[dt] = o[dt] * alpha; }
    const float me = fmaxf(m, -1e29f);
    const float off = on ? f.tadd - me : NEG_BIG;
    const f32x2_t sc2 = {QK_SCL, QK_SCL}, of2 = {off, off}; f32x2_t ps2 = {0.f, 0.f};
#pragma unroll
    for (int r = 0; r < 16; r += 2) { f32x2_t a = {s[r], s[r + 1]}; a = __builtin_elementwise_fma(a, sc2, of2);
        f32x2_t p; p.x = __builtin_amdgcn_exp2f(a.x); p.y = __builtin_amdgcn_exp2f(a.y); s[r] = p.x; s[r + 1] = p.y; ps2 += p; }
    l += ps2.x + ps2.y;
    v4u p0, p1;
    p0.x = cvtpk(s[0], s[1]); p0.y = cvtpk(s[2], s[3]); p0.z = cvtpk(s[4], s[5]); p0.w = cvtpk(s[6], s[7]);
    p1.x = cvtpk(s[8], s[9]); p1.y = cvtpk(s[10], s[11]); p1.z = cvtpk(s[12], s[13]); p1.w = cvtpk(s[14], s[15]);
    pf0 = __builtin_bit_cast(bf16x8, p0); pf1 = __builtin_bit_cast(bf16x8, p1);
}
template <int NDT, int MASK, class F>
__device__ __forceinline__ void softmax_tile(f32x16& s, const F& f, int k0, int hh, f32x16 (&o)[NDT], float& m, float& l, bf16x8& pf0, bf16x8& pf1) { softmax_body<NDT>(s, f, k0, hh, o, m, l, pf0, pf1, MASK); }
template <int NDT, bool MASK, class F>
__device__ __forceinline__ void att_compute(const bf16x8 (&qf)[4], const bf16x8 (&kf)[4], const bf16x8 (&vf)[2 * NDT], const F& f, int k0, int hh, f32x16 (&o)[NDT], float& m, float& l) {
    f32x16 s = MFMA32(kf[0], qf[0], f.cv);
#pragma unroll
    for (int ks = 1; ks < 4; ++ks) s = MFMA32(kf[ks], qf[ks], s);
    bf16x8 pf0, pf1; softmax_tile<NDT, MASK>(s, f, k0, hh, o, m, l, pf0, pf1);
#pragma unroll
    for (int dt = 0; dt < NDT; ++dt) { o[dt] = MFMA32(vf[2 * dt], pf0, o[dt]); o[dt] = MFMA32(vf[2 * dt + 1], pf1, o[dt]); }
}
template <int NDT, bool MASK, class F>
__device__ __forceinline__ void att_compute_lds(const bf16x8 (&qf)[4], const LAS unsigned char* cur, int fk, int fv, const F& f, int k0, int hh, f32x16 (&o)[NDT], float& m, float& l) {
    f32x16 s;
#pragma unroll
    for (int ks = 0; ks < 4; ++ks) { const bf16x8 kf = *(const LAS bf16x8*)(cur + (fk ^ (ks << 5))); s = MFMA32(kf, qf[ks], ks == 0 ? f.cv : s); }
    bf16x8 va0 = *(const LAS bf16x8*)(cur + fv), va1 = *(const LAS bf16x8*)(cur + (fv ^ 32));
    __builtin_amdgcn_sched_barrier(0);
    bf16x8 pf0, pf1; softmax_tile<NDT, MASK>(s, f, k0, hh, o, m, l, pf0, pf1);
#pragma unroll
    for (int dt = 0; dt < NDT; ++dt) { bf16x8 vb0 = va0, vb1 = va1;
        if (dt + 1 < NDT) { vb0 = *(const LAS bf16x8*)(cur + (dt + 1) * 2048 + fv); vb1 = *(const LAS bf16x8*)(cur + (dt + 1) * 2048 + (fv ^ 32)); __builtin_amdgcn_sched_barrier(0); }
        o[dt] = MFMA32(va0, pf0, o[dt]); o[dt] = MFMA32(va1, pf1, o[dt]); va0 = vb0; va1 = vb1; }
}
template <int NDT, class F>
__device__ __forceinline__ void att_range(const bf16x8 (&qf)[4], const bf16* kb, size_t kts, const unsigned char* vb0, const unsigned char* vb1, F& f, int kt0, int kt1, int hh, f32x16 (&o)[NDT], float& m, float& l) {
#pragma unroll 1
    for (int kt = kt1; kt >= kt0; --kt) {
        bf16x8 kf[4], vf[2 * NDT];
        f.fetch(32 * kt); load_k(kb + (size_t)kt * kts, kf); load_v<NDT>(vb0 + (size_t)kt * 4096, vb1 + (size_t)kt * 4096, vf);
        f.rotate(); f.begin(32 * kt);
        if (f.needs_mask(32 * kt)) att_compute<NDT, true>(qf, kf, vf, f, 32 * kt, hh, o, m, l);
        else att_compute<NDT, false>(qf, kf, vf, f, 32 * kt, hh, o, m, l);
    }
}
__device__ __forceinline__ int swz_v(int off) { const int d = (off >> 6) & 31; return (off & ~0x30) | ((((off >> 4) & 3) ^ ((d >> 2) & 3)) << 4); }
template <int K> __device__ __forceinline__ int xor_now(int x) { if (K != 0) asm volatile("v_xor_b32 %0, %1, %0" : "+v"(x) : "n"(K)); return x; }
struct WvStream { const unsigned char* kbase; const unsigned char* vbase; size_t ts; unsigned rs8, kofs, vofs; int fk, fv;
    __device__ __forceinline__ void setup(const void* kb0, size_t rs, const void* vb0, int lane) { asm volatile("" : "+v"(lane)); const int kr = lane & 31, hh = lane >> 5;
        kbase = (const unsigned char*)kb0; vbase = (const unsigned char*)vb0; ts = 32 * rs; rs8 = (unsigned)(8 * rs);
        kofs = (unsigned)(lane >> 3) * (unsigned)rs + (unsigned)((((lane & 7) ^ (lane >> 4)) << 4));
        vofs = (unsigned)swz_v(lane * 16);
        fk = kr * 128 + ((hh ^ ((kr >> 1) & 7)) << 4); fv = 4096 + kr * 64 + ((hh ^ ((kr >> 2) & 3)) << 4); }
    static __device__ __forceinline__ const unsigned char* uni(const unsigned char* p) { unsigned long long v = (unsigned long long)p; asm volatile("" : "+s"(v)); return (const unsigned char*)v; }
    __device__ __forceinline__ void dma_k(int kt, LAS unsigned char* slot) const { const unsigned char* g = kbase + (size_t)kt * ts;
#pragma unroll
        for (int i = 0; i < 4; ++i) __builtin_amdgcn_global_load_lds((const unsigned*)(uni(g + (size_t)i * rs8) + ((i & 1) ? (unsigned)xor_now<64>((int)kofs) : kofs)), (LAS unsigned*)(slot + i * 1024), 16, 0, 0); }
    __device__ __forceinline__ void dma_v(int kt, LAS unsigned char* slot) const { const unsigned char* g = vbase + (size_t)kt * 4096;
#pragma unroll
        for (int i = 0; i < 4; ++i) __builtin_amdgcn_global_load_lds((const unsigned*)(uni(g + i * 1024) + vofs), (LAS unsigned*)(slot + 4096 + i * 1024), 16, 0, 0); } };
#define VMW(n) asm volatile("s_waitcnt vmcnt(" #n ")" ::: "memory")
struct RangeIt { int kt, kt0; __device__ __forceinline__ int next() { const int r = kt >= kt0 ? kt : -1; --kt; return r; } };
template <class F> struct RangePre { F& f; static constexpr bool LANE_MODE = false; __device__ __forceinline__ int operator()(int kt) { f.begin(32 * kt); return f.needs_mask(32 * kt) ? 1 : 0; } };
template <int NDT, class F>
__device__ __forceinline__ void stream_tile(const bf16x8 (&qf)[4], const WvStream& st, LAS unsigned char* cur, LAS unsigned char* nxt, const F& f, f32x16& s, int t0, int t1, int t2, int t3, int hh, f32x16 (&o)[NDT], float& m, float& l, int msk) {
    f32x16 sn;
    if (t1 >= 0) {
        if (t2 >= 0) VMW(12); else VMW(8);
#pragma unroll
        for (int ks = 0; ks < 4; ++ks) { const bf16x8 kf = *(const LAS bf16x8*)(nxt + (ks == 0 ? st.fk : ks == 1 ? xor_now<32>(st.fk) : ks == 2 ? xor_now<64>(st.fk) : xor_now<96>(st.fk))); sn = MFMA32(kf, qf[ks], ks == 0 ? f.cv : sn); }
        if (t3 >= 0) st.dma_k(t3, nxt);
        __builtin_amdgcn_sched_barrier(0);
    }
    bf16x8 pf0, pf1; softmax_body<NDT>(s, f, 32 * t0, hh, o, m, l, pf0, pf1, msk);
    v4u tie = __builtin_bit_cast(v4u, pf0);
    if (t3 >= 0) asm volatile("s_waitcnt vmcnt(12)" : "+v"(tie.x) :: "memory");
    else if (t2 >= 0) asm volatile("s_waitcnt vmcnt(8)" : "+v"(tie.x) :: "memory");
    else if (t1 >= 0) asm volatile("s_waitcnt vmcnt(4)" : "+v"(tie.x) :: "memory");
    else asm volatile("s_waitcnt vmcnt(0)" : "+v"(tie.x) :: "memory");
    pf0 = __builtin_bit_cast(bf16x8, tie);
#pragma unroll
    for (int dt = 0; dt < NDT; ++dt) { const bf16x8 vf0 = *(const LAS bf16x8*)(cur + dt * 2048 + st.fv), vf1 = *(const LAS bf16x8*)(cur + dt * 2048 + xor_now<32>(st.fv));
        o[dt] = MFMA32(vf0, pf0, o[dt]); o[dt] = MFMA32(vf1, pf1, o[dt]); }
    if (t2 >= 0) st.dma_v(t2, cur);
    s = sn;
}
template <int NDT, class F, class It, class Pre>
__device__ __forceinline__ void att_stream(const bf16x8 (&qf)[4], const WvStream& st, LAS unsigned char* ring, F& f, It& it, Pre& pre, int hh, f32x16 (&o)[NDT], float& m, float& l) {
    static_assert(NDT == 2, "one 4 KiB V block per tile");
    int t0 = it.next(); if (t0 < 0) return;
    int t1 = it.next(), t2 = t1 >= 0 ? it.next() : -1, t3 = t2 >= 0 ? it.next() : -1;
    st.dma_k(t0, ring); if (t1 >= 0) st.dma_k(t1, ring + 8192); st.dma_v(t0, ring);
    if (t1 >= 0) VMW(8); else VMW(4);
    f32x16 s;
#pragma unroll
    for (int ks = 0; ks < 4; ++ks) { const bf16x8 kf = *(const LAS bf16x8*)(ring + (ks == 0 ? st.fk : ks == 1 ? xor_now<32>(st.fk) : ks == 2 ? xor_now<64>(st.fk) : xor_now<96>(st.fk))); s = MFMA32(kf, qf[ks], ks == 0 ? f.cv : s); }
    if (t2 >= 0) st.dma_k(t2, ring);
    if (t1 >= 0) st.dma_v(t1, ring + 8192);
    int par = 0;
#pragma unroll 1
    for (;;) {
        LAS unsigned char* cur = ring + par * 8192; LAS unsigned char* nxt = ring + (par ^ 1) * 8192;
        const int msk = pre(t0);
        stream_tile<NDT>(qf, st, cur, nxt, f, s, t0, t1, t2, t3, hh, o, m, l, msk);
        t0 = t1; t1 = t2; t2 = t3; t3 = t2 >= 0 ? it.next() : -1; par ^= 1;
        if (t0 < 0) break;
    }
}
struct SlcIt { unsigned long long um; int pend, tmax;
    __device__ __forceinline__ int next() { if (pend >= 0) { const int r = pend; pend = -1; return r; } if (um == 0ull) return -1;
        const int jb = 63 - __builtin_clzll(um); um &= ~(1ull << jb); if (32 * (2 * jb + 1) > tmax) return 2 * jb; pend = 2 * jb; return 2 * jb + 1; } };
struct SlcPre { SlcBias& f; unsigned long long mask; int t0; static constexpr bool LANE_MODE = true;
    __device__ __forceinline__ int operator()(int kt) { f.bit = (mask >> (kt >> 1)) & 1ull; const bool allsel = __ballot(f.bit ? 1 : 0) == ~0ull; f.begin(32 * kt);
        return 32 * kt + 31 <= t0 ? (allsel ? 0 : 2) : 1; } };
__device__ __forceinline__ int vtb_pos_of_key(int kk) { const int s = kk >> 4, w = kk & 15; return 16 * s + 8 * ((w >> 2) & 1) + 4 * (w >> 3) + (w & 3); }
__device__ __forceinline__ void nsa_item_mfma(const bf16* PROJ, const bf16* KC, const unsigned char* VCB, const unsigned char* VTB, const unsigned long long* SEL, bf16* O, LAS unsigned char* ring  , int bh, int qt, int lane) {
    lane = fresh_lane();
    const int b = bh >> 3, hd = bh & 7, g = hd >> 2, q = lane & 31, hh = lane >> 5, t0 = qt * 32, tq = t0 + q, tmax = t0 + 31;
#define NSA_ROW() ((size_t)b * SEQ + t0 + (fresh_lane() & 31))
    const float slope2 = exp2f(-(float)(hd + 1)) * LOG2E;
    bf16x8 qf[4]; load_qfrag(PROJ + NSA_ROW() * NINP + C_NSAQ + hd * 64 + 8 * hh, qf);
    f32x16 o[2]; unsigned res[16];
    {
        const unsigned long long mask = SEL[(size_t)(b * 2 + g) * SEQ + tq];
        SlcBias f; f.setup(slope2, hh); f.tq = tq;
        WvStream st; st.setup(PROJ + (size_t)b * SEQ * NINP + C_SLCK + g * 64, (size_t)NINP * 2, VTB + vtb_off(b, 7 + g, 0), lane);
        zero_ot<2>(o); float m = NEG_BIG, l = 0.f;
        unsigned ulo = (unsigned)mask, uhi = (unsigned)(mask >> 32);
        { ulo |= (unsigned)lx_i<1>((int)ulo); uhi |= (unsigned)lx_i<1>((int)uhi); ulo |= (unsigned)lx_i<2>((int)ulo); uhi |= (unsigned)lx_i<2>((int)uhi); ulo |= (unsigned)lx_i<4>((int)ulo); uhi |= (unsigned)lx_i<4>((int)uhi);
          ulo |= (unsigned)lx_i<8>((int)ulo); uhi |= (unsigned)lx_i<8>((int)uhi); ulo |= (unsigned)lx_i<16>((int)ulo); uhi |= (unsigned)lx_i<16>((int)uhi); }
        const unsigned long long um = (unsigned long long)(unsigned)__builtin_amdgcn_readfirstlane((int)ulo) | ((unsigned long long)(unsigned)__builtin_amdgcn_readfirstlane((int)uhi) << 32);
        SlcIt it; it.um = um; it.pend = -1; it.tmax = tmax; SlcPre pre{f, mask, t0};
        att_stream<2>(qf, st, ring, f, it, pre, hh, o, m, l);
        l = half_sum(l); const float g1 = sigmoidf_(bf2f(PROJ[NSA_ROW() * NINP + C_GATE + hd * 3 + 1])); const float w = l > 0.f ? g1 / l : 0.f;
#pragma unroll
        for (int dt = 0; dt < 2; ++dt)
#pragma unroll
            for (int r = 0; r < 16; r += 2) res[dt * 8 + (r >> 1)] = cvtpk(o[dt][r] * w, o[dt][r + 1] * w);
    }
    {
        WinBias f; f.setup(slope2, hh); f.tq = tq; f.t0 = t0;
        WvStream st; st.setup(PROJ + (size_t)b * SEQ * NINP + C_WINK + g * 64, (size_t)NINP * 2, VTB + vtb_off(b, 9 + g, 0), lane);
        zero_ot<2>(o); float m = NEG_BIG, l = 0.f;
        RangeIt it; it.kt = qt; it.kt0 = t0 >= 512 ? (t0 - 512) >> 5 : 0; RangePre<WinBias> pre{f};
        att_stream<2>(qf, st, ring, f, it, pre, hh, o, m, l);
        l = half_sum(l); const float g2 = sigmoidf_(bf2f(PROJ[NSA_ROW() * NINP + C_GATE + hd * 3 + 2])); const float w = l > 0.f ? g2 / l : 0.f;
#pragma unroll
        for (int dt = 0; dt < 2; ++dt)
#pragma unroll
            for (int r = 0; r < 16; r += 2) { const unsigned pr = res[dt * 8 + (r >> 1)]; res[dt * 8 + (r >> 1)] = cvtpk(fmaf(o[dt][r], w, lo16(pr)), fmaf(o[dt][r + 1], w, hi16(pr))); }
    }
    {
        CmpBias f; f.setup(16.f * slope2, hh); f.tq = tq; f.ncv = tq >= 31 ? ((tq - 31) >> 4) + 1 : 0; f.ncv = f.ncv > 255 ? 255 : f.ncv;
        f.ncv_min = t0 >= 31 ? ((t0 - 31) >> 4) + 1 : 0; f.ncv_min = f.ncv_min > 255 ? 255 : f.ncv_min;
        int ncm = tmax >= 31 ? ((tmax - 31) >> 4) + 1 : 0; ncm = ncm > 255 ? 255 : ncm;
        WvStream st; st.setup(KC + (size_t)((0 * BATCH + b) * 2 + g) * 256 * 64, 128, VCB + (size_t)(b * 2 + g) * 8 * 4096, lane);
        zero_ot<2>(o); float m = NEG_BIG, l = 0.f;
        RangeIt it; it.kt = ((ncm + 31) >> 5) - 1; it.kt0 = 0; RangePre<CmpBias> pre{f};
        att_stream<2>(qf, st, ring, f, it, pre, hh, o, m, l);
        l = half_sum(l); const float g0 = sigmoidf_(bf2f(PROJ[NSA_ROW() * NINP + C_GATE + hd * 3 + 0])); const float w = l > 0.f ? g0 / l : 0.f;
#pragma unroll
        for (int dt = 0; dt < 2; ++dt)
#pragma unroll
            for (int r = 0; r < 16; r += 2) { const unsigned pr = res[dt * 8 + (r >> 1)]; o[dt][r] = fmaf(o[dt][r], w, lo16(pr)); o[dt][r + 1] = fmaf(o[dt][r + 1], w, hi16(pr)); }
    }
    store_ot<2>(O + NSA_ROW() * DM + O_NSA + hd * 64, o, 1.f, fresh_lane() >> 5);
#undef NSA_ROW
}
struct QuadStream { const unsigned char* kbase; const unsigned char* vbase; size_t ts; unsigned kofs, vofs; int fk, fv, wi;
    __device__ __forceinline__ void setup(const void* kb0, size_t rs, const void* vb0, int lane, int wi_) { asm volatile("" : "+v"(lane)); const int kr = lane & 31, hh = lane >> 5; wi = wi_;
        kbase = (const unsigned char*)kb0 + (size_t)(8 * wi_) * rs; vbase = (const unsigned char*)vb0 + wi_ * 1024; ts = 32 * rs;
        const int row = 8 * wi_ + (lane >> 3);
        kofs = (unsigned)(lane >> 3) * (unsigned)rs + (unsigned)((((lane & 7) ^ ((row >> 1) & 7)) << 4));
        vofs = (unsigned)swz_v(lane * 16);
        fk = kr * 128 + ((hh ^ ((kr >> 1) & 7)) << 4); fv = 4096 + kr * 64 + ((hh ^ ((kr >> 2) & 3)) << 4); }
    __device__ __forceinline__ void dma(int kt, LAS unsigned char* slot) const {
        __builtin_amdgcn_global_load_lds((const unsigned*)(WvStream::uni(kbase + (size_t)kt * ts) + kofs), (LAS unsigned*)(slot + wi * 1024), 16, 0, 0);
        __builtin_amdgcn_global_load_lds((const unsigned*)(WvStream::uni(vbase + (size_t)kt * 4096) + vofs), (LAS unsigned*)(slot + 4096 + wi * 1024), 16, 0, 0); } };
constexpr int QD = 6;
template <class F, class It, class Pre>
__device__ __forceinline__ void quad_stream(const bf16x8 (&qf)[4], const QuadStream& st, LAS unsigned char* ring, F& f, It itC, It itD, Pre& pre, int n_own, int nsteps, int hh, f32x16 (&o)[2], float& m, float& l) {
    asm volatile("s_waitcnt vmcnt(0) lgkmcnt(0)" ::: "memory"); __builtin_amdgcn_s_barrier(); asm volatile("" ::: "memory");
    int lastv = 0;
#pragma unroll
    for (int i = 0; i < QD; ++i) { int t = itD.next(); if (t < 0) t = lastv; else lastv = t; st.dma(t, ring + i * 8192); }
#pragma unroll 1
    for (int k = 0; k < nsteps; ++k) {
        asm volatile("s_waitcnt vmcnt(10) lgkmcnt(0)" ::: "memory");
        __builtin_amdgcn_s_barrier(); asm volatile("" ::: "memory");
        { int t = itD.next(); if (t < 0) t = lastv; else lastv = t; st.dma(t, ring + ((k + QD) & 7) * 8192); }
        if (k < n_own) {
            const int t0 = itC.next(); const int msk = pre(t0);
            const LAS unsigned char* cur = ring + (k & 7) * 8192;
            f32x16 s;
#pragma unroll
            for (int ks = 0; ks < 4; ++ks) { const bf16x8 kf = *(const LAS bf16x8*)(cur + (st.fk ^ (ks << 5))); s = MFMA32(kf, qf[ks], ks == 0 ? f.cv : s); }
            bf16x8 pf0, pf1; softmax_body<2>(s, f, 32 * t0, hh, o, m, l, pf0, pf1, msk);
#pragma unroll
            for (int dt = 0; dt < 2; ++dt) { const bf16x8 vf0 = *(const LAS bf16x8*)(cur + dt * 2048 + st.fv), vf1 = *(const LAS bf16x8*)(cur + dt * 2048 + (st.fv ^ 32));
                o[dt] = MFMA32(vf0, pf0, o[dt]); o[dt] = MFMA32(vf1, pf1, o[dt]); }
        }
    }
}
__device__ __forceinline__ int slc_tiles(unsigned long long um, int t0) { return um == 0ull ? 0 : 2 * __builtin_popcountll(um) - ((t0 & 32) ? 0 : 1); }
__device__ __forceinline__ int win_tiles(int qt) { const int t0 = 32 * qt; return qt - (t0 >= 512 ? (t0 - 512) >> 5 : 0) + 1; }
__device__ __forceinline__ int cmp_tiles(int qt) { const int tmax = 32 * qt + 31; int ncm = tmax >= 31 ? ((tmax - 31) >> 4) + 1 : 0; ncm = ncm > 255 ? 255 : ncm; return (ncm + 31) >> 5; }
__device__ __forceinline__ unsigned long long tile_union(unsigned long long mask) {
    unsigned ulo = (unsigned)mask, uhi = (unsigned)(mask >> 32);
    ulo |= (unsigned)lx_i<1>((int)ulo); uhi |= (unsigned)lx_i<1>((int)uhi); ulo |= (unsigned)lx_i<2>((int)ulo); uhi |= (unsigned)lx_i<2>((int)uhi); ulo |= (unsigned)lx_i<4>((int)ulo); uhi |= (unsigned)lx_i<4>((int)uhi);
    ulo |= (unsigned)lx_i<8>((int)ulo); uhi |= (unsigned)lx_i<8>((int)uhi); ulo |= (unsigned)lx_i<16>((int)ulo); uhi |= (unsigned)lx_i<16>((int)uhi);
    return (unsigned long long)(unsigned)__builtin_amdgcn_readfirstlane((int)ulo) | ((unsigned long long)(unsigned)__builtin_amdgcn_readfirstlane((int)uhi) << 32); }
__device__ __forceinline__ void nsa_quad_item(const bf16* PROJ, const bf16* KC, const unsigned char* VCB, const unsigned char* VTB, const unsigned long long* SEL, bf16* O, LAS unsigned char* lds, int bg, int jp, int wave) {
    const int lane = fresh_lane();
    const int b = bg >> 1, g = bg & 1, wi = wave & 3, qd = wave >> 2, hd = 4 * g + wi, qt = 2 * jp + qd, qto = 2 * jp + (qd ^ 1), q = lane & 31, hh = lane >> 5, t0 = qt * 32, tq = t0 + q, tmax = t0 + 31;
    LAS unsigned char* ring = lds + qd * 65536;
#define NSA_ROW() ((size_t)b * SEQ + t0 + (fresh_lane() & 31))
    const float slope2 = exp2f(-(float)(hd + 1)) * LOG2E;
    bf16x8 qf[4]; load_qfrag(PROJ + NSA_ROW() * NINP + C_NSAQ + hd * 64 + 8 * hh, qf);
    f32x16 o[2]; unsigned res[16];
    {
        const unsigned long long mask = SEL[(size_t)(b * 2 + g) * SEQ + tq], masko = SEL[(size_t)(b * 2 + g) * SEQ + 32 * qto + q];
        const unsigned long long um = tile_union(mask), umo = tile_union(masko);
        const int n_own = slc_tiles(um, t0), n_oth = slc_tiles(umo, 32 * qto);
        SlcBias f; f.setup(slope2, hh); f.tq = tq;
        QuadStream st; st.setup(PROJ + (size_t)b * SEQ * NINP + C_SLCK + g * 64, (size_t)NINP * 2, VTB + vtb_off(b, 7 + g, 0), lane, wi);
        zero_ot<2>(o); float m = NEG_BIG, l = 0.f;
        SlcIt it; it.um = um; it.pend = -1; it.tmax = tmax; SlcPre pre{f, mask, t0};
        quad_stream(qf, st, ring, f, it, it, pre, n_own, n_own > n_oth ? n_own : n_oth, hh, o, m, l);
        l = half_sum(l); const float g1 = sigmoidf_(bf2f(PROJ[NSA_ROW() * NINP + C_GATE + hd * 3 + 1])); const float w = l > 0.f ? g1 / l : 0.f;
#pragma unroll
        for (int dt = 0; dt < 2; ++dt)
#pragma unroll
            for (int r = 0; r < 16; r += 2) res[dt * 8 + (r >> 1)] = cvtpk(o[dt][r] * w, o[dt][r + 1] * w);
    }
    {
        WinBias f; f.setup(slope2, hh); f.tq = tq; f.t0 = t0;
        QuadStream st; st.setup(PROJ + (size_t)b * SEQ * NINP + C_WINK + g * 64, (size_t)NINP * 2, VTB + vtb_off(b, 9 + g, 0), lane, wi);
        zero_ot<2>(o); float m = NEG_BIG, l = 0.f;
        RangeIt it; it.kt = qt; it.kt0 = t0 >= 512 ? (t0 - 512) >> 5 : 0; RangePre<WinBias> pre{f};
        const int n_own = win_tiles(qt), n_oth = win_tiles(qto);
        quad_stream(qf, st, ring, f, it, it, pre, n_own, n_own > n_oth ? n_own : n_oth, hh, o, m, l);
        l = half_sum(l); const float g2 = sigmoidf_(bf2f(PROJ[NSA_ROW() * NINP + C_GATE + hd * 3 + 2])); const float w = l > 0.f ? g2 / l : 0.f;
#pragma unroll
        for (int dt = 0; dt < 2; ++dt)
#pragma unroll
            for (int r = 0; r < 16; r += 2) { const unsigned pr = res[dt * 8 + (r >> 1)]; res[dt * 8 + (r >> 1)] = cvtpk(fmaf(o[dt][r], w, lo16(pr)), fmaf(o[dt][r + 1], w, hi16(pr))); }
    }
    {
        CmpBias f; f.setup(16.f * slope2, hh); f.tq = tq; f.ncv = tq >= 31 ? ((tq - 31) >> 4) + 1 : 0; f.ncv = f.ncv > 255 ? 255 : f.ncv;
        f.ncv_min = t0 >= 31 ? ((t0 - 31) >> 4) + 1 : 0; f.ncv_min = f.ncv_min > 255 ? 255 : f.ncv_min;
        QuadStream st; st.setup(KC + (size_t)((0 * BATCH + b) * 2 + g) * 256 * 64, 128, VCB + (size_t)(b * 2 + g) * 8 * 4096, lane, wi);
        zero_ot<2>(o); float m = NEG_BIG, l = 0.f;
        const int n_own = cmp_tiles(qt), n_oth = cmp_tiles(qto);
        RangeIt it; it.kt = n_own - 1; it.kt0 = 0; RangePre<CmpBias> pre{f};
        quad_stream(qf, st, ring, f, it, it, pre, n_own, n_own > n_oth ? n_own : n_oth, hh, o, m, l);
        l = half_sum(l); const float g0 = sigmoidf_(bf2f(PROJ[NSA_ROW() * NINP + C_GATE + hd * 3 + 0])); const float w = l > 0.f ? g0 / l : 0.f;
#pragma unroll
        for (int dt = 0; dt < 2; ++dt)
#pragma unroll
            for (int r = 0; r < 16; r += 2) { const unsigned pr = res[dt * 8 + (r >> 1)]; o[dt][r] = fmaf(o[dt][r], w, lo16(pr)); o[dt][r + 1] = fmaf(o[dt][r + 1], w, hi16(pr)); }
    }
    store_ot<2>(O + NSA_ROW() * DM + O_NSA + hd * 64, o, 1.f, fresh_lane() >> 5);
#undef NSA_ROW
    asm volatile("s_waitcnt vmcnt(0) lgkmcnt(0)" ::: "memory"); __builtin_amdgcn_s_barrier(); asm volatile("" ::: "memory");
}
__device__ __forceinline__ void dil_item_mfma(const bf16* PROJ, const unsigned char* VTB, bf16* O, LAS unsigned char* ring  , int bj, int r16, int qt8, int lane) {
    lane = fresh_lane();
    const int b = bj / 3, j = bj % 3, q = lane & 31, hh = lane >> 5, i16 = qt8 * 32 + q, tq = r16 + 16 * i16; const size_t row = (size_t)b * SEQ + tq;
    f32x16 o[3][2]; float m[3], l[3];
#pragma unroll
    for (int g = 0; g < 3; ++g) { const int head = 3 * g + j, d = g == 0 ? 1 : (g == 1 ? 4 : 16), seg = SEQ / d, rd = r16 % d;
        DilBias f; f.setup(exp2f(-8.f * (float)(head + 1) / 9.f) * LOG2E * (float)d, hh); f.iq = tq / d;
        const int imin = (r16 + 16 * (qt8 * 32)) / d, imax = (r16 + 16 * (qt8 * 32 + 31)) / d;
        const int kt0 = imin >= 128 ? (imin - 128) >> 5 : 0, kt1 = imax >> 5;
        bf16x8 qf[4]; load_qfrag(PROJ + row * NINP + C_DILQ + head * 64 + 8 * hh, qf);
        WvStream st; st.setup(PROJ + ((size_t)b * SEQ + rd) * NINP + C_DILK + head * 64, (size_t)d * NINP * 2, VTB + vtb_off(b, 11 + head, rd * (seg >> 5)), lane);
        zero_ot<2>(o[g]); m[g] = NEG_BIG; l[g] = 0.f;
        RangeIt it; it.kt = kt1; it.kt0 = kt0; RangePre<DilBias> pre{f};
        att_stream<2>(qf, st, ring, f, it, pre, hh, o[g], m[g], l[g]);
        l[g] = half_sum(l[g]);
    }
    const float mx = fmaxf(m[0], fmaxf(m[1], m[2]));
    const float e0 = __builtin_amdgcn_exp2f(m[0] - mx), e1 = __builtin_amdgcn_exp2f(m[1] - mx), e2 = __builtin_amdgcn_exp2f(m[2] - mx);
    const float inv = 1.f / (l[0] * e0 + l[1] * e1 + l[2] * e2);
    store_ot<2>(O + row * DM + O_DIL + (0 + j) * 64, o[0], e0 * inv, hh);
    store_ot<2>(O + row * DM + O_DIL + (3 + j) * 64, o[1], e1 * inv, hh);
    store_ot<2>(O + row * DM + O_DIL + (6 + j) * 64, o[2], e2 * inv, hh);
}
__device__ __forceinline__ void compress_item_mfma(const bf16* PROJ, const bf16* W1T, const bf16* W2T, const float* PW1, bf16* KC, unsigned char* VCB, int it, LAS unsigned char* lds, int wave, int lane) {
    const int kv = it >> 5, b = (it >> 4) & 1, g = (it >> 3) & 1, ct = it & 7, cl = lane & 31, hh = lane >> 5;
    const int colbase = (kv ? C_CMPV : C_CMPK) + g * 64, tokbase = 16 * (32 * ct + cl);
    const bf16* w1t = W1T + (size_t)kv * 64 * 2048 + (size_t)cl * 2048 + 8 * hh;
    f32x16 hT[2]; zero_ot<2>(hT);
#pragma unroll 8
    for (int s = 16 * wave; s < 16 * wave + 16; ++s) { int tok = tokbase + (s >> 2); tok = tok < SEQ ? tok : SEQ - 1;
        const bf16x8 bfr = *(const GAS bf16x8*)(PROJ + ((size_t)b * SEQ + tok) * NINP + colbase + 16 * (s & 3) + 8 * hh);
        const bf16x8 a0 = *(const GAS bf16x8*)(w1t + 16 * s), a1 = *(const GAS bf16x8*)(w1t + (size_t)32 * 2048 + 16 * s);
        hT[0] = MFMA32(a0, bfr, hT[0]); hT[1] = MFMA32(a1, bfr, hT[1]); }
    v4u w2f[2][2][2];
    if (wave == 0) {
#pragma unroll
        for (int n2t = 0; n2t < 2; ++n2t)
#pragma unroll
            for (int nt = 0; nt < 2; ++nt)
#pragma unroll
                for (int s2 = 0; s2 < 2; ++s2) { const bf16* wp = W2T + (size_t)kv * 64 * 64 + (size_t)(32 * n2t + cl) * 64 + 32 * nt + 16 * s2 + 4 * hh;
                    const v2u lo = *(const GAS v2u*)wp, hi = *(const GAS v2u*)(wp + 8); v4u a; a.x = lo.x; a.y = lo.y; a.z = hi.x; a.w = hi.y; w2f[n2t][nt][s2] = a; } }
    LAS float* part = (LAS float*)lds;
#pragma unroll
    for (int nt = 0; nt < 2; ++nt)
#pragma unroll
        for (int r = 0; r < 16; ++r) part[(wave * 32 + nt * 16 + r) * 64 + lane] = hT[nt][r];
    __syncthreads();
    if (wave == 0) {
#pragma unroll 1
        for (int w = 1; w < 8; ++w) { const LAS float* pw = part + (size_t)(w * 32) * 64 + lane;
#pragma unroll
            for (int nt = 0; nt < 2; ++nt)
#pragma unroll
                for (int r = 0; r < 16; ++r) hT[nt][r] += pw[(nt * 16 + r) * 64]; }
        bf16x8 xf[2][2];
#pragma unroll
        for (int nt = 0; nt < 2; ++nt) {
#pragma unroll
            for (int g4 = 0; g4 < 4; ++g4) { const f32x4 pb = *(const f32x4*)(PW1 + kv * 64 + 32 * nt + 8 * g4 + 4 * hh);
                hT[nt][4 * g4] = gelu_tanh(hT[nt][4 * g4] + pb.x); hT[nt][4 * g4 + 1] = gelu_tanh(hT[nt][4 * g4 + 1] + pb.y); hT[nt][4 * g4 + 2] = gelu_tanh(hT[nt][4 * g4 + 2] + pb.z); hT[nt][4 * g4 + 3] = gelu_tanh(hT[nt][4 * g4 + 3] + pb.w); }
#pragma unroll
            for (int s2 = 0; s2 < 2; ++s2) { v4u p; p.x = cvtpk(hT[nt][8 * s2], hT[nt][8 * s2 + 1]); p.y = cvtpk(hT[nt][8 * s2 + 2], hT[nt][8 * s2 + 3]); p.z = cvtpk(hT[nt][8 * s2 + 4], hT[nt][8 * s2 + 5]); p.w = cvtpk(hT[nt][8 * s2 + 6], hT[nt][8 * s2 + 7]);
                xf[nt][s2] = __builtin_bit_cast(bf16x8, p); } }
        f32x16 oT[2]; zero_ot<2>(oT);
#pragma unroll
        for (int n2t = 0; n2t < 2; ++n2t)
#pragma unroll
            for (int nt = 0; nt < 2; ++nt)
#pragma unroll
                for (int s2 = 0; s2 < 2; ++s2) oT[n2t] = MFMA32(__builtin_bit_cast(bf16x8, w2f[n2t][nt][s2]), xf[nt][s2], oT[n2t]);
        if (kv == 0) store_ot<2>(KC + ((size_t)((0 * BATCH + b) * 2 + g) * 256 + 32 * ct + cl) * 64, oT, 1.f, hh);
        else { bf16* vb = (bf16*)(VCB + (size_t)((b * 2 + g) * 8 + ct) * 4096) + vtb_pos_of_key(cl);
#pragma unroll
            for (int n2t = 0; n2t < 2; ++n2t)
#pragma unroll
                for (int r = 0; r < 16; ++r) vb[n2t * 1024 + ((r & 3) + 8 * (r >> 2) + 4 * hh) * 32] = (bf16)(cvtpk(oT[n2t][r], 0.f) & 0xffffu); }
    }
    __syncthreads();
}
__device__ __forceinline__ void pre_attn(const bf16* PROJ, const float* fbias, unsigned char* ws, int layer, LAS unsigned char* lds, int bid, int G, int gw, int NGW, int wave, int lane) {
    const int bstride = G >= 64 ? G / 64 : 1;
    for (int it = bid / bstride; it < 64 && bid % bstride == 0; it += G / bstride)
        compress_item_mfma(PROJ, (const bf16*)(ws + WS_W1T) + (size_t)layer * 2 * 64 * 2048, (const bf16*)(ws + WS_W2T) + (size_t)layer * 2 * 64 * 64, (const float*)(ws + WS_PW1) + layer * 2 * 64,
                           (bf16*)(ws + WS_KC), ws + WS_VCB, it, lds, wave, lane);
    for (int ci = (bid - 1) / bstride; ci < BATCH * 7 && bid >= 1 && (bid - 1) % bstride == 0; ci += G / bstride)
        fox_cum_block(PROJ, fbias, (float*)(ws + WS_CUM), ci, lds, wave, lane);
    if (bstride == 4 && G % 4 == 0 && G >= 64) { const bool cum = bid % 4 == 1 && (bid - 1) / 4 < BATCH * 7;
        if (bid % 4 != 0 && !cum) { int ncum = (bid + 2) / 4; ncum = ncum > BATCH * 7 ? BATCH * 7 : ncum;
            const int idx = (bid / 4) * 3 + (bid % 4 - 1) - ncum, nw = (G - G / 4 - BATCH * 7) * NWAVES;
            for (int it = idx * NWAVES + wave; it < BATCH * NHS * VTB_KB; it += nw) vprep_item(PROJ, ws + WS_VTB, it, (LAS unsigned*)(lds + wave * 16384), lane); } }
    else for (int it = gw; it < BATCH * NHS * VTB_KB; it += NGW) vprep_item(PROJ, ws + WS_VTB, it, (LAS unsigned*)(lds + wave * 16384), lane);
}
__device__ __forceinline__ void qk_tile(const bf16x8 (&qf)[4], const bf16* kp, f32x16& s) {
#pragma unroll
    for (int r = 0; r < 16; ++r) s[r] = 0.f;
#pragma unroll
    for (int ks = 0; ks < 4; ++ks) { const bf16x8 kf = *(const bf16x8*)(kp + 16 * ks); s = MFMA32(kf, qf[ks], s); }
}
__device__ __forceinline__ void nsa_select_mfma(const bf16* PROJ, const bf16* KC, unsigned long long* SEL, LAS unsigned* scr  , int it, int lane) {
    const int b = it >> 8, g = (it >> 7) & 1, qt = it & 127, q = lane & 31, hh = lane >> 5, t0 = qt * 32, tq = t0 + q, tmax = t0 + 31; const size_t row = (size_t)b * SEQ + tq;
    int ncv = tq >= 31 ? ((tq - 31) >> 4) + 1 : 0; ncv = ncv > 255 ? 255 : ncv;
    int ncm = tmax >= 31 ? ((tmax - 31) >> 4) + 1 : 0; ncm = ncm > 255 ? 255 : ncm;
    const int ntile = (ncm + 31) >> 5;
    const bf16* kb = KC + ((size_t)((0 * BATCH + b) * 2 + g) * 256 + q) * 64 + 8 * hh;
    const bf16* qb = PROJ + row * NINP + C_NSAQ + (4 * g) * 64 + 8 * hh;
    float mh[4], ih[4];
#pragma unroll
    for (int jh = 0; jh < 4; ++jh) { CmpSel f; f.slope2 = exp2f(-(float)(4 * g + jh + 1)) * LOG2E; f.tq = tq; f.ncv = ncv;
        bf16x8 qf[4]; load_qfrag(qb + jh * 64, qf);
        float m = NEG_BIG, l = 0.f;
#pragma unroll 1
        for (int T = 0; T < ntile; ++T) { f32x16 s; qk_tile(qf, kb + (size_t)(32 * T) * 64, s);
            float mx = NEG_BIG;
#pragma unroll
            for (int r = 0; r < 16; ++r) { s[r] = f(s[r], 32 * T + (r & 3) + 8 * (r >> 2) + 4 * hh, r); mx = fmaxf(mx, s[r]); }
            mx = half_max(mx);
            const float mn = fmaxf(m, mx); float ps = 0.f;
#pragma unroll
            for (int r = 0; r < 16; ++r) ps += __builtin_amdgcn_exp2f(s[r] - mn);
            l = fmaf(l, __builtin_amdgcn_exp2f(m - mn), ps); m = mn; }
        l = half_sum(l);
        mh[jh] = m; ih[jh] = (ncv > 0 && l > 0.f) ? 1.f / l : 0.f;
        asm volatile("" ::: "memory"); }
    const int cur = tq >> 6; float carry = 0.f;
    LAS unsigned* kq = scr + q * 65;
#pragma unroll 1
    for (int T = 0; T < 8; ++T) { f32x16 acc;
#pragma unroll
        for (int r = 0; r < 16; ++r) acc[r] = 0.f;
        if (T < ntile) {
#pragma unroll
            for (int jh = 0; jh < 4; ++jh) { CmpSel f; f.slope2 = exp2f(-(float)(4 * g + jh + 1)) * LOG2E; f.tq = tq; f.ncv = ncv;
                bf16x8 qf[4]; load_qfrag(qb + jh * 64, qf); f32x16 s; qk_tile(qf, kb + (size_t)(32 * T) * 64, s);
#pragma unroll
                for (int r = 0; r < 16; ++r) acc[r] = fmaf(__builtin_amdgcn_exp2f(f(s[r], 32 * T + (r & 3) + 8 * (r >> 2) + 4 * hh, r) - mh[jh]), ih[jh], acc[r]);
                asm volatile("" ::: "memory"); } }
        float x3[4];
#pragma unroll
        for (int g4 = 0; g4 < 4; ++g4) x3[g4] = half_other(acc[4 * g4 + 3], hh);
#pragma unroll
        for (int g4 = 0; g4 < 4; ++g4) { const int idx = 4 * T + g4, j = 2 * idx + hh;
            const float prev3 = hh ? x3[g4] : (g4 > 0 ? x3[g4 - 1] : carry);
            const float imp = prev3 + 2.f * (acc[4 * g4] + acc[4 * g4 + 1] + acc[4 * g4 + 2]) + acc[4 * g4 + 3];
            const bool causal = 64 * j <= tq, forced = j == 0 || j == cur || j == cur - 1;
            const float scv = causal ? (forced ? 1e4f : imp) : 0.f;
            kq[j] = (__builtin_bit_cast(unsigned, scv) & ~63u) | (unsigned)(63 - j); }
        carry = x3[3]; }
    LDS_WAIT(); asm volatile("" ::: "memory");
    unsigned key[32];
#pragma unroll
    for (int idx = 0; idx < 32; ++idx) key[idx] = kq[2 * idx + hh];
    int rank[32];
#pragma unroll
    for (int idx = 0; idx < 32; ++idx) rank[idx] = 0;
#pragma unroll 2
    for (int jj = 0; jj < 64; ++jj) { const unsigned kv = kq[jj];
#pragma unroll
        for (int idx = 0; idx < 32; ++idx) rank[idx] += kv > key[idx] ? 1 : 0; }
    LDS_WAIT(); asm volatile("" ::: "memory");
    unsigned mlo = 0u, mhi = 0u;
#pragma unroll
    for (int idx = 0; idx < 32; ++idx) { const bool sel = rank[idx] < 16 && 64 * (2 * idx + hh) <= tq;
        const unsigned bit = sel ? (1u << ((2 * idx) & 31)) << hh : 0u;
        if (idx < 16) mlo |= bit; else mhi |= bit; }
    mlo = half_or(mlo); mhi = half_or(mhi);
    if (hh == 0) SEL[(size_t)(b * 2 + g) * SEQ + tq] = (unsigned long long)mlo | ((unsigned long long)mhi << 32);
}
__device__ __forceinline__ void qk_tile_lds(const bf16x8 (&qf)[4], const LAS unsigned char* kt, int fk, f32x16& s) {
    bf16x8 kf[4];
#pragma unroll
    for (int ks = 0; ks < 4; ++ks) kf[ks] = *(const LAS bf16x8*)(kt + (fk ^ (ks << 5)));
#pragma unroll
    for (int r = 0; r < 16; ++r) s[r] = 0.f;
#pragma unroll
    for (int ks = 0; ks < 4; ++ks) s = MFMA32(kf[ks], qf[ks], s);
}
__device__ __forceinline__ void nsa_select_coop(const bf16* PROJ, const bf16* KC, unsigned long long* SEL, LAS unsigned char* lds, int pair, int tid) {
    const int wave = tid >> 6, lane = tid & 63, sub = wave >> 2, jh = wave & 3, it = 2 * pair + sub;
    const int b = it >> 8, g = (it >> 7) & 1, qt = it & 127, q = lane & 31, hh = lane >> 5, t0 = qt * 32, tq = t0 + q, tmax = t0 + 31; const size_t row = (size_t)b * SEQ + tq;
    int ncv = tq >= 31 ? ((tq - 31) >> 4) + 1 : 0; ncv = ncv > 255 ? 255 : ncv;
    int ncm = tmax >= 31 ? ((tmax - 31) >> 4) + 1 : 0; ncm = ncm > 255 ? 255 : ncm;
    const int ntile = (ncm + 31) >> 5;
    LAS float* impb = (LAS float*)(lds + sub * 49152);
    LAS unsigned* kq = (LAS unsigned*)(lds + sub * 49152 + 33280) + q * 65;
    LAS unsigned* mk = (LAS unsigned*)(lds + sub * 49152 + 41600) + q * 2;
    LAS unsigned char* kl = lds + 98304;
    {   const int tmx = 32 * ((2 * pair + 1) & 127) + 31; int nc = tmx >= 31 ? ((tmx - 31) >> 4) + 1 : 0; nc = nc > 255 ? 255 : nc; const int nrow = 32 * ((nc + 31) >> 5);
        const GAS v4u* src = (const GAS v4u*)(KC + (size_t)((0 * BATCH + b) * 2 + g) * 256 * 64);
        for (int i = tid; i < nrow * 8; i += NWAVES * 64) { const int rw = i >> 3, c = i & 7; *(LAS v4u*)(kl + rw * 128 + ((c ^ ((rw >> 1) & 7)) << 4)) = src[i]; } }
    const int fk = q * 128 + ((hh ^ ((q >> 1) & 7)) << 4);
    CmpSel f; f.slope2 = exp2f(-(float)(4 * g + jh + 1)) * LOG2E; f.tq = tq; f.ncv = ncv;
    bf16x8 qf[4]; load_qfrag(PROJ + row * NINP + C_NSAQ + (4 * g + jh) * 64 + 8 * hh, qf);
    __syncthreads();
    float m = NEG_BIG, l = 0.f;
#pragma unroll 1
    for (int T = 0; T < ntile; ++T) { f32x16 s; qk_tile_lds(qf, kl + T * 4096, fk, s);
        float mx = NEG_BIG;
#pragma unroll
        for (int r = 0; r < 16; ++r) { s[r] = f(s[r], 32 * T + (r & 3) + 8 * (r >> 2) + 4 * hh, r); mx = fmaxf(mx, s[r]); }
        mx = half_max(mx);
        const float mn = fmaxf(m, mx); float ps = 0.f;
#pragma unroll
        for (int r = 0; r < 16; ++r) ps += __builtin_amdgcn_exp2f(s[r] - mn);
        l = fmaf(l, __builtin_amdgcn_exp2f(m - mn), ps); m = mn; }
    l = half_sum(l);
    const float inv = (ncv > 0 && l > 0.f) ? 1.f / l : 0.f;
    if (lane < 32 && jh == 0) { unsigned z = 0u; asm volatile("" : "+v"(z)); mk[0] = z; mk[1] = z; }
    float carry = 0.f;
    LAS float* ib = impb + (jh * 32 + q) * 65;
#pragma unroll 1
    for (int T = 0; T < 8; ++T) { f32x16 acc;
#pragma unroll
        for (int r = 0; r < 16; ++r) acc[r] = 0.f;
        if (T < ntile) { f32x16 s; qk_tile_lds(qf, kl + T * 4096, fk, s);
#pragma unroll
            for (int r = 0; r < 16; ++r) acc[r] = __builtin_amdgcn_exp2f(f(s[r], 32 * T + (r & 3) + 8 * (r >> 2) + 4 * hh, r) - m) * inv; }
        float x3[4];
#pragma unroll
        for (int g4 = 0; g4 < 4; ++g4) x3[g4] = half_other(acc[4 * g4 + 3], hh);
#pragma unroll
        for (int g4 = 0; g4 < 4; ++g4) { const int j = 2 * (4 * T + g4) + hh;
            const float prev3 = hh ? x3[g4] : (g4 > 0 ? x3[g4 - 1] : carry);
            ib[j] = prev3 + 2.f * (acc[4 * g4] + acc[4 * g4 + 1] + acc[4 * g4 + 2]) + acc[4 * g4 + 3]; }
        carry = x3[3]; }
    __syncthreads();
    const int cur = tq >> 6;
#pragma unroll
    for (int i = 0; i < 8; ++i) { const int j = 2 * (8 * jh + i) + hh; const LAS float* p = impb + q * 65 + j;
        const float imp = ((p[0] + p[32 * 65]) + p[2 * 32 * 65]) + p[3 * 32 * 65];
        const bool causal = 64 * j <= tq, forced = j == 0 || j == cur || j == cur - 1;
        const float scv = causal ? (forced ? 1e4f : imp) : 0.f;
        kq[j] = (__builtin_bit_cast(unsigned, scv) & ~63u) | (unsigned)(63 - j); }
    __syncthreads();
    unsigned key[8]; int rank[8];
#pragma unroll
    for (int i = 0; i < 8; ++i) { key[i] = kq[2 * (8 * jh + i) + hh]; rank[i] = 0; }
#pragma unroll 4
    for (int jj = 0; jj < 64; ++jj) { const unsigned kv = kq[jj];
#pragma unroll
        for (int i = 0; i < 8; ++i) rank[i] += kv > key[i] ? 1 : 0; }
    unsigned bits = 0u;
#pragma unroll
    for (int i = 0; i < 8; ++i) { const int j = 2 * (8 * jh + i) + hh; if (rank[i] < 16 && 64 * j <= tq) bits |= 1u << (j & 31); }
    if (bits) __hip_atomic_fetch_or(mk + (jh >> 1), bits, __ATOMIC_RELAXED, __HIP_MEMORY_SCOPE_WORKGROUP);
    __syncthreads();
    if (jh == 0 && hh == 0) SEL[(size_t)(b * 2 + g) * SEQ + tq] = (unsigned long long)mk[0] | ((unsigned long long)mk[1] << 32);
    __syncthreads();
}
template <int NDT, class F>
__device__ __forceinline__ void coop_step(const bf16x8 (&qf)[4], const LAS unsigned char* buf, int fk, int fv, int vsub  , F& f, int st, int t0_mine, int hh, f32x16 (&o)[NDT], float& m, float& l) {
    const int k0 = 64 * st, k1 = k0 + 32;
    if (k0 > t0_mine) return;
    bf16x8 pf0, pf1;
    if (k1 <= t0_mine) {
        f32x16 sA, sB;
#pragma unroll
        for (int ks = 0; ks < 4; ++ks) { const bf16x8 kf = *(const LAS bf16x8*)(buf + 4096 + (fk ^ (ks << 5))); sA = MFMA32(kf, qf[ks], ks == 0 ? f.c1() : sA); }
        if (NDT == 2) {
#pragma unroll
            for (int ks = 0; ks < 4; ++ks) { const bf16x8 kf = *(const LAS bf16x8*)(buf + (fk ^ (ks << 5))); sB = MFMA32(kf, qf[ks], ks == 0 ? f.c0() : sB); }
            if (st > 0) f.fetch2(st - 1);
            __builtin_amdgcn_sched_barrier(0); }
        f.begin(k1); softmax_body<NDT>(sA, f, k1, hh, o, m, l, pf0, pf1, k1 == t0_mine ? 1 : 0);
#pragma unroll
        for (int dt = 0; dt < NDT; ++dt) { const bf16x8 vf0 = *(const LAS bf16x8*)(buf + 4096 + dt * 2048 + fv + vsub), vf1 = *(const LAS bf16x8*)(buf + 4096 + dt * 2048 + ((fv + vsub) ^ 32));
            o[dt] = MFMA32(vf0, pf0, o[dt]); o[dt] = MFMA32(vf1, pf1, o[dt]); }
        if (NDT != 2) {
#pragma unroll
            for (int ks = 0; ks < 4; ++ks) { const bf16x8 kf = *(const LAS bf16x8*)(buf + (fk ^ (ks << 5))); sB = MFMA32(kf, qf[ks], ks == 0 ? f.c0() : sB); }
            if (st > 0) f.fetch2(st - 1); }
        f.begin(k0); softmax_body<NDT>(sB, f, k0, hh, o, m, l, pf0, pf1, 0);
#pragma unroll
        for (int dt = 0; dt < NDT; ++dt) { const bf16x8 vf0 = *(const LAS bf16x8*)(buf + dt * 2048 + fv), vf1 = *(const LAS bf16x8*)(buf + dt * 2048 + (fv ^ 32));
            o[dt] = MFMA32(vf0, pf0, o[dt]); o[dt] = MFMA32(vf1, pf1, o[dt]); }
    } else {
        f32x16 sB;
#pragma unroll
        for (int ks = 0; ks < 4; ++ks) { const bf16x8 kf = *(const LAS bf16x8*)(buf + (fk ^ (ks << 5))); sB = MFMA32(kf, qf[ks], ks == 0 ? f.c0() : sB); }
        if (st > 0) f.fetch2(st - 1);
        f.begin(k0); softmax_body<NDT>(sB, f, k0, hh, o, m, l, pf0, pf1, 1);
#pragma unroll
        for (int dt = 0; dt < NDT; ++dt) { const bf16x8 vf0 = *(const LAS bf16x8*)(buf + dt * 2048 + fv), vf1 = *(const LAS bf16x8*)(buf + dt * 2048 + (fv ^ 32));
            o[dt] = MFMA32(vf0, pf0, o[dt]); o[dt] = MFMA32(vf1, pf1, o[dt]); }
    }
}
template <int NDT, int NMAP> struct CoopGeom { static constexpr int KB = NMAP * 8192, VS = NDT * 2048, TB = KB + 2 * VS; };
template <int NDT, int NMAP, class F>
__device__ __forceinline__ void coop_pass(const bf16x8 (&qf)[4], const bf16* kcol0, const bf16* kcol1, const unsigned char* vtb0, const unsigned char* vtb1, F& f, int step_last, int t0_mine, int mapsel,
                                          LAS unsigned char* sbuf, int tid, int hh, f32x16 (&o)[NDT], float& m, float& l) {
    typedef CoopGeom<NDT, NMAP> Gm;
    const int lane = tid & 63;
    const int skey = tid >> 3, sch = tid & 7;
    const size_t ksoff = (size_t)skey * NINP + sch * 8;
    const int kdst = skey * 128 + ((sch ^ ((skey >> 1) & 7)) << 4);
    const int w8 = tid * 16;
    const unsigned char* vsrc = (NDT == 4 ? ((w8 >= 4096 ? vtb1 : vtb0) + (w8 & 4095)) : (vtb0 + (size_t)(w8 >> 12) * 4096 + (w8 & 4095)));
    const int vdst = Gm::KB + (NDT == 4 ? ((w8 & 4096) + swz_v(w8 & 4095)) : ((w8 >> 12) * Gm::VS + swz_v(w8 & 4095)));
    const int fk = mapsel * 8192 + (lane & 31) * 128 + ((hh ^ (((lane & 31) >> 1) & 7)) << 4);
    const int fv = Gm::KB + (lane & 31) * 64 + ((hh ^ (((lane & 31) >> 2) & 3)) << 4);
    v4u kr0[2], kr1[2], vr0[2], vr1[2];
#define CP_LOAD(S, st_) do { const size_t ko = ksoff + (size_t)(64 * (st_)) * NINP; const size_t vo = (size_t)(2 * (st_)) * 4096; \
        kr0[S] = *(const GAS v4u*)(kcol0 + ko); if (NMAP == 2) kr1[S] = *(const GAS v4u*)(kcol1 + ko); \
        vr0[S] = *(const GAS v4u*)(vsrc + vo); if (NDT == 4) vr1[S] = *(const GAS v4u*)(vsrc + vo + 4096); } while (0)
#define CP_PARK(S, buf) do { *(LAS v4u*)((buf) + kdst) = kr0[S]; if (NMAP == 2) *(LAS v4u*)((buf) + 8192 + kdst) = kr1[S]; \
        *(LAS v4u*)((buf) + vdst) = vr0[S]; if (NDT == 4) *(LAS v4u*)((buf) + vdst + Gm::VS) = vr1[S]; } while (0)
#define CP_COMPUTE(st_, buf) do { if constexpr (NDT == 2) coop_step<NDT>(qf, (buf), fk, fv, Gm::VS - 4096, f, (st_), t0u, hh, o, m, l); else { \
        _Pragma("unroll") for (int sub = 1; sub >= 0; --sub) { const int k0 = 64 * (st_) + 32 * sub; \
        if (k0 <= t0_mine) { f.begin(k0); \
            if (k0 == t0_mine) att_compute_lds<NDT, true>(qf, (buf) + sub * 4096, fk, fv + sub * (Gm::VS - 4096), f, k0, hh, o, m, l); \
            else att_compute_lds<NDT, false>(qf, (buf) + sub * 4096, fk, fv + sub * (Gm::VS - 4096), f, k0, hh, o, m, l); } } } } while (0)
#define CP_BAR() do { asm volatile("s_waitcnt lgkmcnt(0)" ::: "memory"); __builtin_amdgcn_s_barrier(); asm volatile("" ::: "memory"); } while (0)
    LAS unsigned char* b0 = sbuf; LAS unsigned char* b1 = sbuf + Gm::TB;
    CP_LOAD(0, step_last); if (step_last >= 1) CP_LOAD(1, step_last - 1);
    const int t0u = __builtin_amdgcn_readfirstlane(t0_mine);
    f.fetch2(t0u >> 6);
    CP_PARK(0, b0);
    CP_BAR();
#pragma unroll 1
    for (int st = step_last; st >= 0; st -= 2) {
        if (st - 2 >= 0) CP_LOAD(0, st - 2);
        __builtin_amdgcn_sched_barrier(0);
        CP_COMPUTE(st, b0);
        if (st - 1 >= 0) CP_PARK(1, b1);
        CP_BAR();
        if (st - 1 < 0) break;
        if (st - 3 >= 0) CP_LOAD(1, st - 3);
        __builtin_amdgcn_sched_barrier(0);
        CP_COMPUTE(st - 1, b1);
        if (st - 2 >= 0) CP_PARK(0, b0);
        CP_BAR();
    }
#undef CP_LOAD
#undef CP_PARK
#undef CP_COMPUTE
#undef CP_BAR
    __syncthreads();
}
__device__ __forceinline__ void fox_coop(const bf16* PROJ, const float* CUM, const unsigned char* VTB, bf16* O, int bh, int c, LAS unsigned char* sbuf, int tid) {
    const int wave = tid >> 6, lane = tid & 63, b = bh / 7, hd = bh % 7, q = lane & 31, hh = lane >> 5, qt = 8 * c + wave, tq = 32 * qt + q; const size_t row = (size_t)b * SEQ + tq;
    bf16x8 qf[4]; load_qfrag(PROJ + row * NINP + C_FOXQ + hd * 64 + 8 * hh, qf);
    FoxBias f; f.cum2 = CUM + (size_t)(b * 7 + hd) * SEQ; f.tadd = -QK_SCL * f.cum2[tq]; f.tq = tq; f.t0 = 32 * qt; f.hh = hh;
    f32x16 o[2]; zero_ot<2>(o); float m = NEG_BIG, l = 0.f;
    const bf16* kc = PROJ + (size_t)b * SEQ * NINP + C_FOXK + hd * 64;
    coop_pass<2, 1>(qf, kc, kc, VTB + vtb_off(b, hd, 0), VTB, f, 4 * c + 3, 32 * qt, 0, sbuf, tid, hh, o, m, l);
    l = half_sum(l);
    store_ot<2>(O + row * DM + O_FOX + hd * 64, o, 1.f / l, hh);
}
__device__ __forceinline__ void dif_coop(const bf16* PROJ, const unsigned char* VTB, bf16* O, float lam, const float* subg, float oscale, int bh, int c, LAS unsigned char* sbuf, int tid) {
    const int wave = tid >> 6, lane = tid & 63, b = bh >> 2, hd = bh & 3, q = lane & 31, hh = lane >> 5, mp = wave >> 2, qt = 4 * c + (wave & 3), tq = 32 * qt + q; const size_t row = (size_t)b * SEQ + tq;
    AlibiCausal f; f.setup(exp2f(-2.f * (float)(hd + 1)) * LOG2E, hh); f.tq = tq; f.t0 = 32 * qt;
    bf16x8 qf[4]; load_qfrag(PROJ + row * NINP + C_DIFQ + hd * 128 + mp * 64 + 8 * hh, qf);
    f32x16 o[4]; zero_ot<4>(o); float m = NEG_BIG, l = 0.f;
    const bf16* kc = PROJ + (size_t)b * SEQ * NINP + C_DIFK + hd * 128;
    coop_pass<4, 2>(qf, kc, kc + 64, VTB + vtb_off(b, 20 + 2 * hd, 0), VTB + vtb_off(b, 21 + 2 * hd, 0), f, (4 * c + 3) >> 1, 32 * qt, mp, sbuf, tid, hh, o, m, l);
    l = half_sum(l);
    const float sc = mp ? lam / l : 1.f / l;
    LAS float* xb = (LAS float*)(sbuf + (wave & 3) * 16384) + lane;
    if (mp) {
#pragma unroll
        for (int dt = 0; dt < 4; ++dt)
#pragma unroll
            for (int r = 0; r < 16; ++r) xb[(dt * 16 + r) * 64] = o[dt][r] * sc; }
    __syncthreads();
    if (!mp) { float ss = 0.f;
#pragma unroll
        for (int dt = 0; dt < 4; ++dt)
#pragma unroll
            for (int r = 0; r < 16; ++r) { const float v = o[dt][r] * sc - xb[(dt * 16 + r) * 64]; o[dt][r] = v; ss = fmaf(v, v, ss); }
        ss = half_sum(ss);
        const float rs = rsqrtf(ss * (1.f / 128.f) + 1e-6f) * oscale;
#pragma unroll
        for (int dt = 0; dt < 4; ++dt) {
#pragma unroll
            for (int g = 0; g < 4; ++g) { const f32x4 gg = *(const f32x4*)(subg + 32 * dt + 8 * g + 4 * hh);
                o[dt][4 * g] *= gg.x; o[dt][4 * g + 1] *= gg.y; o[dt][4 * g + 2] *= gg.z; o[dt][4 * g + 3] *= gg.w; }
            asm volatile("" ::: "memory"); }
        store_ot<4>(O + row * DM + O_DIF + hd * 128, o, rs, hh); }
    __syncthreads();
}
struct Args { const float* in[18]; float* out; unsigned char* ws; int ph_lo, ph_hi; };
#define CAS __attribute__((address_space(4)))
__device__ __forceinline__ unsigned long long karg64(int off) { return *(volatile CAS unsigned long long*)((CAS char*)__builtin_amdgcn_kernarg_segment_ptr() + off); }
__device__ __forceinline__ int karg32(int off) { return *(volatile CAS int*)((CAS char*)__builtin_amdgcn_kernarg_segment_ptr() + off); }
#define ARG_IN(i) ((const float*)karg64(8 * (i)))
#define ARG_OUT() ((float*)karg64(8 * 18))
#define ARG_WS() ((unsigned char*)karg64(8 * 19))
static_assert(sizeof(Args) == 8 * 20 + 8, "Args layout");
enum { A_X = 0, A_C, A_ADAW, A_ADAB, A_GMIX, A_GFFN, A_WIN, A_FBIAS, A_W1, A_W2, A_POS, A_LAM, A_SUBG, A_WOUT, A_WGATE, A_WUP, A_WDOWN, A_GFINAL };
#define WSP(T, off) ((T*)(ws + (off)))
constexpr int CW_XQ = 32768;
#define XQ_HEAD(cls, q) ((gu32*)(ARG_WS() + WS_CTL) + CW_XQ + ((((layer) * 5 + (cls)) * 8 + (q)) * 2 + rep) * 16)
#ifndef PROBE_KEEP
#define PROBE_KEEP 31
#endif
#define PK(bit) (rep == 0 || (PROBE_KEEP & (bit)))
template <int ATTM> __device__ __forceinline__ void attention_phase(int layer, int lane, int rep, LAS unsigned char* lds, int wave) {
    asm volatile("" : "+s"(wave));
#define WG_DRAW(cls, q) LAS int* slot = (LAS int*)(lds + MISC_OFF + 64); \
        if (threadIdx.x == 0) *slot = (int)__hip_atomic_fetch_add(XQ_HEAD(cls, q), 1u, RLX_AGENT); \
        __syncthreads(); const int it = *slot; __syncthreads();
    if ((ATTM & 2) && PK(2)) {
#pragma unroll 1
        for (int qq = 0; qq < 8; ++qq) { const int q = ((int)(xb_xcc_id() & 7u) + qq) & 7;
            for (;;) { WG_DRAW(0, q); if (it >= 32) break;
                unsigned char* ws = ARG_WS(); int tid = threadIdx.x; asm volatile("" : "+v"(tid));
                const float* lamv = ARG_IN(A_LAM) + (size_t)layer * 4 * 64;
                const float lam_init = 0.8f - 0.6f * expf(-0.3f * (float)layer);
                const float sa = wave_sum(lamv[lane] * lamv[64 + lane]), sb = wave_sum(lamv[128 + lane] * lamv[192 + lane]);
                const float lam = expf(sa) - expf(sb) + lam_init;
                dif_coop(WSP(bf16, WS_PROJ), ws + WS_VTB, WSP(bf16, WS_O), lam, ARG_IN(A_SUBG) + (size_t)layer * 128, 1.f - lam_init, q, 31 - it, lds, tid); } } }
    if ((ATTM & 1) && PK(1)) {
#pragma unroll 1
        for (int qq = 0; qq < 8; ++qq) { const int q = ((int)(xb_xcc_id() & 7u) + qq) & 7; const int two = q + 8 < BATCH * 7 ? 1 : 0;
            for (;;) { WG_DRAW(1, q); if (it >= (two ? 32 : 16)) break;
                unsigned char* ws = ARG_WS(); int tid = threadIdx.x; asm volatile("" : "+v"(tid));
                const int bh = two ? ((it & 1) ? q + 8 : q) : q, c = 15 - (two ? (it >> 1) : it);
                fox_coop(WSP(bf16, WS_PROJ), WSP(float, WS_CUM), ws + WS_VTB, WSP(bf16, WS_O), bh, c, lds, tid); } } }
    if ((ATTM & 4) && PK(4)) {
#pragma unroll 1
        for (int qq = 0; qq < 8; ++qq) { const int q = ((int)(xb_xcc_id() & 7u) + qq) & 7;
            for (;;) { WG_DRAW(2, q); if (it >= 32) break; unsigned char* ws = ARG_WS();
                nsa_quad_item(WSP(bf16, WS_PROJ), WSP(bf16, WS_KC), ws + WS_VCB, ws + WS_VTB, WSP(unsigned long long, WS_SEL), WSP(bf16, WS_O), lds, q >> 1, 2 * (31 - it) + (q & 1), wave); } } }
#undef WG_DRAW
#define WV_DRAW(cls, q, n) int it = 0; if (__builtin_amdgcn_mbcnt_hi(~0u, __builtin_amdgcn_mbcnt_lo(~0u, 0u)) == 0u) it = (int)__hip_atomic_fetch_add(XQ_HEAD(cls, q), (unsigned)(n), RLX_AGENT); it = __builtin_amdgcn_readfirstlane(it);
    if ((ATTM & 8) && PK(8)) {
#pragma unroll 1
        for (int qq = 0; qq < 8; ++qq) { const int q = ((int)(xb_xcc_id() & 7u) + qq) & 7;
            for (;;) { WV_DRAW(3, q, 1); if (it >= 96) break; unsigned char* ws = ARG_WS();
                const int chunk = 3 * q + it / 32, idx = (chunk & 3) * 32 + (it & 31);
                dil_item_mfma(WSP(bf16, WS_PROJ), ws + WS_VTB, WSP(bf16, WS_O), lds + wave * 16384, chunk >> 2, idx & 15, idx >> 4, lane); } } }
    if (!(ATTM & 32) && PK(16) && layer + 1 < DEPTH) {
#pragma unroll 1
        for (int qq = 0; qq < 8; ++qq) { const int q = ((int)(xb_xcc_id() & 7u) + qq) & 7;
            for (;;) { WV_DRAW(4, q, 4); if (it >= I_LAYER / 8) break; unsigned char* ws = ARG_WS();
#pragma unroll 1
                for (int k = it; k < it + 4 && k < I_LAYER / 8; ++k) conv_item(ARG_IN(A_WIN), ARG_IN(A_WOUT), ARG_IN(A_WGATE), ARG_IN(A_WUP), ARG_IN(A_WDOWN), ws, layer + 1, q * (I_LAYER / 8) + k, lds + wave * 16384, fresh_lane()); } } }
#undef WV_DRAW
}
static_assert(I_LAYER % 8 == 0, "conversion items split evenly over the 8 queues");
template <int PHM, int ATTM> __global__ void __launch_bounds__(NWAVES * 64, 2) fwd_kernel(Args args) {
    extern __shared__ __attribute__((aligned(16))) unsigned char lds_raw[];
    LAS unsigned char* lds = (LAS unsigned char*)lds_raw;
    for (int u = threadIdx.x; u < (LDS_BYTES - LDSCTL_OFF) / 4; u += NWAVES * 64) ((LAS unsigned*)(lds + LDSCTL_OFF))[u] = 0u;
    __syncthreads();
    XcdBarrier bar; bar.bar = nullptr; bar.x = 0; bar.st = nullptr;
    if (N_LAUNCH_MODE == 0) bar = xcd_barrier_post((unsigned*)(ARG_WS() + WS_CTL) + CW_BAR, (volatile LAS unsigned*)(lds + MISC_OFF) + 8);
    const int lo = karg32(8 * 20), hi = karg32(8 * 20 + 4);
#define IN(k) (lo <= (k) && (k) < hi)
#ifndef DUP_PHASE
#define DUP_PHASE -1
#endif
#define REP(k) for (int rep_ = 0; rep_ < (DUP_PHASE == (k) ? 2 : 1); ++rep_, (DUP_PHASE == (k) ? xcd_barrier(bar) : (void)0))
#define IDX() int tid = threadIdx.x, bid = blockIdx.x, G = gridDim.x; asm volatile("" : "+v"(tid)); asm volatile("" : "+s"(bid), "+s"(G)); \
    const int lane = tid & 63, wave = __builtin_amdgcn_readfirstlane(tid >> 6), gw = bid * NWAVES + wave, NGW = G * NWAVES; (void)lane; (void)gw; (void)NGW; (void)wave
#define EN(b) ((PHM >> (b)) & 1)
#define SEAM(k) do { if (N_LAUNCH_MODE == 0 && IN(k) && IN((k) + 1)) xcd_barrier(bar); } while (0)

    REP(0) if (IN(0) && EN(0)) { IDX();
        { unsigned char* ws = ARG_WS(); p0_weights(ARG_IN(A_WIN), ARG_IN(A_WOUT), ARG_IN(A_WGATE), ARG_IN(A_WUP), ARG_IN(A_WDOWN), ws, lds + wave * 16384, gw, NGW, lane); }
        __syncthreads();
        { unsigned char* ws = ARG_WS(); p0_mod(ARG_IN(A_C), ARG_IN(A_ADAW), ARG_IN(A_ADAB), WSP(float, WS_MOD), lds, bid, G, tid, wave, lane); }
        __syncthreads();
        { unsigned char* ws = ARG_WS(); p0_cmpw(ARG_IN(A_W1), ARG_IN(A_W2), ARG_IN(A_POS), ws, lds, gw, NGW, bid, G, wave, lane); }
    }
    SEAM(0);
#pragma unroll 1
    for (int layer = 0; layer < DEPTH; ++layer) {
        const int pb = 1 + layer * NPL;
        REP(1) if (IN(pb + 0) && EN(1)) { IDX(); unsigned char* ws = ARG_WS(); const float* mod = WSP(float, WS_MOD) + (size_t)layer * BATCH * NADA;
            if (layer == 0) norm_mod_rows(ARG_IN(A_X), ARG_IN(A_GMIX) + (size_t)layer * DM, mod + 0, mod + DM, WSP(bf16, WS_U), gw, NGW, lane);
            else norm_mod_rows_b(WSP(bf16, WS_H), ARG_IN(A_GMIX) + (size_t)layer * DM, mod + 0, mod + DM, WSP(bf16, WS_U), gw, NGW, lane); }
        SEAM(pb + 0);
        REP(2) if (IN(pb + 1) && EN(2)) { IDX(); unsigned char* ws = ARG_WS();
            pg8::Gemm g{WSP(bf16, WS_U), WSP(bf16, WS_W + (size_t)layer * W_LAYER + W_IN), M, NINP, DM}; pg8::StaticOrder S; S.init(M, NINP, G, bid);
            pg8::EpiBf16 E{WSP(bf16, WS_PROJ), NINP}; pg8::gemm_phase<pg8::EpiBf16, pg8::StaticOrder, true, true>(lds, g, S, E); }
        SEAM(pb + 1);
        REP(3) if (IN(pb + 2) && EN(3)) { IDX(); unsigned char* ws = ARG_WS();
            pre_attn(WSP(bf16, WS_PROJ), ARG_IN(A_FBIAS) + layer * 7, ws, layer, lds, bid, G, gw, NGW, wave, lane); }
        SEAM(pb + 2);
        REP(4) if (IN(pb + 3) && EN(4)) { IDX(); unsigned char* ws = ARG_WS(); for (int pair = bid; pair < 256; pair += G) nsa_select_coop(WSP(bf16, WS_PROJ), WSP(bf16, WS_KC), WSP(unsigned long long, WS_SEL), lds, pair, tid); }
        SEAM(pb + 3);
        if (IN(pb + 4) && EN(5)) for (int rep = 0; rep < (DUP_PHASE == 5 ? 2 : 1); ++rep, (DUP_PHASE == 5 ? xcd_barrier(bar) : (void)0)) { IDX();
            attention_phase<ATTM>(layer, lane, rep, lds, wave); }
        SEAM(pb + 4);
        REP(6) if (IN(pb + 5) && EN(6)) { IDX(); unsigned char* ws = ARG_WS(); const float* mod = WSP(float, WS_MOD) + (size_t)layer * BATCH * NADA;
            pg8::Gemm g{WSP(bf16, WS_O), WSP(bf16, WS_W + (size_t)layer * W_LAYER + W_OUT), M, DM, DM}; pg8::StaticOrder S; S.init(M, DM, G, bid);
            pg8::EpiResidB E{layer == 0 ? (const void*)ARG_IN(A_X) : (const void*)WSP(bf16, WS_H), rep_ ? WSP(bf16, WS_PROJ) : WSP(bf16, WS_H), DM, mod + 2 * DM, NADA, layer == 0 ? 1 : 0}; pg8::gemm_phase<pg8::EpiResidB, pg8::StaticOrder, false, true>(lds, g, S, E); }
        SEAM(pb + 5);
        if (IN(pb + 6) && EN(7)) { IDX(); unsigned char* ws = ARG_WS(); const float* mod = WSP(float, WS_MOD) + (size_t)layer * BATCH * NADA;
            norm_mod_rows_b(WSP(bf16, WS_H), ARG_IN(A_GFFN) + (size_t)layer * DM, mod + 3 * DM, mod + 4 * DM, WSP(bf16, WS_U), gw, NGW, lane); }
        SEAM(pb + 6);
        REP(8) if (IN(pb + 7) && EN(8)) { IDX(); unsigned char* ws = ARG_WS();
            pg8::Gemm g{WSP(bf16, WS_U), WSP(bf16, WS_W + (size_t)layer * W_LAYER + W_GU), M, NGU, DM}; pg8::StaticOrder S; S.init(M, NGU, G, bid);
            pg8::EpiSwiglu E{WSP(bf16, WS_ACT), DFF}; pg8::gemm_phase<pg8::EpiSwiglu, pg8::StaticOrder, true, true>(lds, g, S, E); }
        SEAM(pb + 7);
        REP(9) if (IN(pb + 8) && EN(9)) { IDX(); unsigned char* ws = ARG_WS(); const float* mod = WSP(float, WS_MOD) + (size_t)layer * BATCH * NADA;
            pg8::Gemm g{WSP(bf16, WS_ACT), WSP(bf16, WS_W + (size_t)layer * W_LAYER + W_D), M, DM, DFF}; pg8::StaticOrder S; S.init(M, DM, G, bid);
            pg8::EpiResidB E{(const void*)WSP(bf16, WS_H), rep_ ? WSP(bf16, WS_PROJ) : WSP(bf16, WS_H), DM, mod + 5 * DM, NADA, 0}; pg8::gemm_phase<pg8::EpiResidB, pg8::StaticOrder, false, true>(lds, g, S, E); }
        SEAM(pb + 8);
    }
    if (IN(NPH - 1) && EN(10)) { IDX(); unsigned char* ws = ARG_WS(); norm_final_rows(WSP(bf16, WS_H), ARG_IN(A_GFINAL), ARG_OUT(), gw, NGW, lane); }
#undef IN
#undef SEAM
}

typedef void (*kern_t)(Args);
#if N_LAUNCH_MODE != 0
static kern_t kern_of(int kind, int am) {
    switch (kind) {
        case 0: return fwd_kernel<1 << 0, 0>; case 1: return fwd_kernel<1 << 1, 0>; case 2: return fwd_kernel<1 << 2, 0>; case 3: return fwd_kernel<1 << 3, 0>; case 4: return fwd_kernel<1 << 4, 0>;
        case 5: return am == 1 ? fwd_kernel<1 << 5, 1> : am == 2 ? fwd_kernel<1 << 5, 2> : am == 4 ? fwd_kernel<1 << 5, 4> : fwd_kernel<1 << 5, 8>;
        case 6: return fwd_kernel<1 << 6, 0>; case 7: return fwd_kernel<1 << 7, 0>; case 8: return fwd_kernel<1 << 8, 0>; case 9: return fwd_kernel<1 << 9, 0>; default: return fwd_kernel<1 << 10, 0>;
    }
}
#endif
extern "C" void kernel_launch(void* const* d_in, const int* in_sizes, int n_in, void* d_out, int out_size, void* d_ws, size_t ws_size, hipStream_t stream) {
    static int grid = 0;
    if (grid == 0) {
        if (n_in != 18 || in_sizes[0] != M * DM || out_size != M * DM || ws_size < WS_END) { fprintf(stderr, "kernel_launch: unexpected shapes (n_in %d, in0 %d, out %d, ws %zu < %zu); nothing launched\n", n_in, n_in > 0 ? in_sizes[0] : -1, out_size, ws_size, (size_t)WS_END); grid = -1; return; }
        int dev = 0, cus = 0;
        if (hipGetDevice(&dev) != hipSuccess || hipDeviceGetAttribute(&cus, hipDeviceAttributeMultiprocessorCount, dev) != hipSuccess) { fprintf(stderr, "kernel_launch: device query failed\n"); grid = -1; return; }
#if N_LAUNCH_MODE == 0
        {
            int per_cu = 0;
            if (hipFuncSetAttribute((const void*)fwd_kernel<0xFFFF, 15>, hipFuncAttributeMaxDynamicSharedMemorySize, LDS_BYTES) != hipSuccess) { fprintf(stderr, "kernel_launch: hipFuncSetAttribute failed\n"); grid = -1; return; }
            if (hipOccupancyMaxActiveBlocksPerMultiprocessor(&per_cu, (const void*)fwd_kernel<0xFFFF, 15>, NWAVES * 64, LDS_BYTES) != hipSuccess || per_cu < 1)
                fprintf(stderr, "kernel_launch: note: occupancy query reports %d workgroups per CU\n", per_cu);
        }
#else
        for (int k = 0; k <= 10; ++k) for (int am = 1; am <= 8; am <<= 1)
            if (hipFuncSetAttribute((const void*)kern_of(k, am), hipFuncAttributeMaxDynamicSharedMemorySize, LDS_BYTES) != hipSuccess) { fprintf(stderr, "kernel_launch: hipFuncSetAttribute failed\n"); grid = -1; return; }
#endif
        (void)hipGetLastError();
        grid = cus;
    }
    if (grid < 0) return;
    if (hipMemsetAsync((char*)d_ws + WS_CTL, 0, CTL_ZERO_BYTES, stream) != hipSuccess) { fprintf(stderr, "kernel_launch: hipMemsetAsync failed\n"); return; }
    Args a{};
    for (int i = 0; i < 18; ++i) a.in[i] = (const float*)d_in[i];
    a.out = (float*)d_out; a.ws = (unsigned char*)d_ws;
#if N_LAUNCH_MODE == 0
    {
        a.ph_lo = 0; a.ph_hi = NPH;
        hipLaunchKernelGGL((fwd_kernel<0xFFFF, 15>), dim3(grid), dim3(NWAVES * 64), LDS_BYTES, stream, a);
        const hipError_t le = hipPeekAtLastError();
        if (le != hipSuccess) fprintf(stderr, "kernel_launch: launch failed: %s\n", hipGetErrorName(le));
    }
#else
    {
        for (int p = 0; p < NPH; ++p) { a.ph_lo = p; a.ph_hi = p + 1;
            const int kind = p == 0 ? 0 : (p == NPH - 1 ? 10 : 1 + (p - 1) % NPL);
            for (int am = 1; am <= (kind == 5 ? 8 : 1); am <<= 1) {
                hipLaunchKernelGGL(kern_of(kind, am), dim3(grid), dim3(NWAVES * 64), LDS_BYTES, stream, a);
                const hipError_t le = hipPeekAtLastError();
                if (le != hipSuccess) { fprintf(stderr, "kernel_launch: launch %d failed: %s\n", p, hipGetErrorName(le)); return; } } }
    }
#endif
}
```

Measured before the change: 4.561 ms.

## Defer layer-0 FFN weight conversion into attention phase and use fast intrinsics

Phase 0 now converts only the layer-0 input and output projection weights. The layer-0 gate/up/down weight conversion moves into the layer-0 attention phase as queue-drawn work items that fill idle waves. Several math helpers switch to hardware exp2/rcp intrinsics and packed bf16 conversion. The compressor MLP loads its W2 fragments per use instead of preloading them, and its unroll factor is reduced. This shortens the serial startup phase but relies on the new queue slot being zeroed and the conversion finishing before the FFN phase, and the fast math slightly changes numerics.

```diff
diff --git a/kernel.hip b/kernel.hip
--- a/kernel.hip
+++ b/kernel.hip
@@ -44,7 +44,7 @@
                     *(u32x4*)(rowp + bj * HALF) = w; } }
     }
 };
-__device__ __forceinline__ float silu_mul(float g, float u) { return g / (1.0f + __expf(-g)) * u; }
+__device__ __forceinline__ float silu_mul(float g, float u) { return g * __builtin_amdgcn_rcpf(1.0f + __builtin_amdgcn_exp2f(-1.4426950408889634f * g)) * u; }
 struct EpiSwiglu {
     static constexpr bool PERM = true, AFTER_DRAIN = false;
     bf16_t* O; int ldc;
@@ -308,7 +308,8 @@
 #define LDS_WAIT() asm volatile("s_waitcnt lgkmcnt(0)" ::: "memory")
 #define VM_WAIT() asm volatile("s_waitcnt vmcnt(0)" ::: "memory")
 __device__ __forceinline__ unsigned f2bf(float f) { unsigned u = __builtin_bit_cast(unsigned, f); return (u + 0x7fffu + ((u >> 16) & 1u)) >> 16; }
-__device__ __forceinline__ unsigned pk2(float lo, float hi) { return f2bf(lo) | (f2bf(hi) << 16); }
+typedef float pk2_f2_t __attribute__((ext_vector_type(2))); typedef __bf16 pk2_b2_t __attribute__((ext_vector_type(2)));
+__device__ __forceinline__ unsigned pk2(float lo, float hi) { pk2_f2_t v = {lo, hi}; pk2_b2_t b = __builtin_convertvector(v, pk2_b2_t); return __builtin_bit_cast(unsigned, b); }
 __device__ __forceinline__ float bf2f(bf16 x) { return __builtin_bit_cast(float, (unsigned)x << 16); }
 __device__ __forceinline__ float lo16(unsigned w) { return __builtin_bit_cast(float, w << 16); }
 __device__ __forceinline__ float hi16(unsigned w) { return __builtin_bit_cast(float, w & 0xffff0000u); }
@@ -425,8 +426,8 @@
         ((v4u*)p)[c] = w; }
 }
 __device__ __forceinline__ float log_sigmoid(float x) { return fminf(x, 0.f) - log1pf(__expf(-fabsf(x))); }
-__device__ __forceinline__ float sigmoidf_(float x) { return 1.f / (1.f + __expf(-x)); }
-__device__ __forceinline__ float gelu_tanh(float x) { const float u = 0.7978845608028654f * (x + 0.044715f * x * x * x); return 0.5f * x * (1.f + tanhf(u)); }
+__device__ __forceinline__ float sigmoidf_(float x) { return __builtin_amdgcn_rcpf(1.f + __builtin_amdgcn_exp2f(-1.4426950408889634f * x)); }
+__device__ __forceinline__ float gelu_tanh(float x) { const float u = 0.7978845608028654f * (x + 0.044715f * x * x * x); return x * __builtin_amdgcn_rcpf(1.f + __builtin_amdgcn_exp2f(-2.885390081777927f * u)); }
 
 __device__ __forceinline__ void tr_item(const float* W, int K, int N, int srccol, bf16* WT, int destrow0, int k0, LAS float* scr, int lane) {
 #pragma unroll 8
@@ -482,7 +483,7 @@
     }
 }
 __device__ __forceinline__ void p0_weights(const float* w_in, const float* w_out, const float* w_gate, const float* w_up, const float* w_down, unsigned char* ws, LAS unsigned char* scr, int gw, int NGW, int lane) {
-    for (int it = gw; it < I_LAYER; it += NGW) conv_item(w_in, w_out, w_gate, w_up, w_down, ws, 0, it, scr, lane);
+    for (int it = gw; it < I_IN + I_OUT; it += NGW) conv_item(w_in, w_out, w_gate, w_up, w_down, ws, 0, it, scr, lane);
 }
 __device__ __forceinline__ void p0_mod(const float* c, const float* ada_w, const float* ada_b, float* MOD, LAS unsigned char* lds, int bid, int G, int tid, int wave, int lane) {
     LAS float* cact = (LAS float*)lds;
@@ -1004,7 +1005,7 @@
     lane = fresh_lane();
     const int b = bh >> 3, hd = bh & 7, g = hd >> 2, q = lane & 31, hh = lane >> 5, t0 = qt * 32, tq = t0 + q, tmax = t0 + 31;
 #define NSA_ROW() ((size_t)b * SEQ + t0 + (fresh_lane() & 31))
-    const float slope2 = exp2f(-(float)(hd + 1)) * LOG2E;
+    const float slope2 = __builtin_amdgcn_exp2f(-(float)(hd + 1)) * LOG2E;
     bf16x8 qf[4]; load_qfrag(PROJ + NSA_ROW() * NINP + C_NSAQ + hd * 64 + 8 * hh, qf);
     f32x16 o[2]; unsigned res[16];
     {
@@ -1101,7 +1102,7 @@
     const int b = bg >> 1, g = bg & 1, wi = wave & 3, qd = wave >> 2, hd = 4 * g + wi, qt = 2 * jp + qd, qto = 2 * jp + (qd ^ 1), q = lane & 31, hh = lane >> 5, t0 = qt * 32, tq = t0 + q, tmax = t0 + 31;
     LAS unsigned char* ring = lds + qd * 65536;
 #define NSA_ROW() ((size_t)b * SEQ + t0 + (fresh_lane() & 31))
-    const float slope2 = exp2f(-(float)(hd + 1)) * LOG2E;
+    const float slope2 = __builtin_amdgcn_exp2f(-(float)(hd + 1)) * LOG2E;
     bf16x8 qf[4]; load_qfrag(PROJ + NSA_ROW() * NINP + C_NSAQ + hd * 64 + 8 * hh, qf);
     f32x16 o[2]; unsigned res[16];
     {
@@ -1156,7 +1157,7 @@
     f32x16 o[3][2]; float m[3], l[3];
 #pragma unroll
     for (int g = 0; g < 3; ++g) { const int head = 3 * g + j, d = g == 0 ? 1 : (g == 1 ? 4 : 16), seg = SEQ / d, rd = r16 % d;
-        DilBias f; f.setup(exp2f(-8.f * (float)(head + 1) / 9.f) * LOG2E * (float)d, hh); f.iq = tq / d;
+        DilBias f; f.setup(__builtin_amdgcn_exp2f(-8.f * (float)(head + 1) / 9.f) * LOG2E * (float)d, hh); f.iq = tq / d;
         const int imin = (r16 + 16 * (qt8 * 32)) / d, imax = (r16 + 16 * (qt8 * 32 + 31)) / d;
         const int kt0 = imin >= 128 ? (imin - 128) >> 5 : 0, kt1 = imax >> 5;
         bf16x8 qf[4]; load_qfrag(PROJ + row * NINP + C_DILQ + head * 64 + 8 * hh, qf);
@@ -1178,20 +1179,11 @@
     const int colbase = (kv ? C_CMPV : C_CMPK) + g * 64, tokbase = 16 * (32 * ct + cl);
     const bf16* w1t = W1T + (size_t)kv * 64 * 2048 + (size_t)cl * 2048 + 8 * hh;
     f32x16 hT[2]; zero_ot<2>(hT);
-#pragma unroll 8
+#pragma unroll 4
     for (int s = 16 * wave; s < 16 * wave + 16; ++s) { int tok = tokbase + (s >> 2); tok = tok < SEQ ? tok : SEQ - 1;
         const bf16x8 bfr = *(const GAS bf16x8*)(PROJ + ((size_t)b * SEQ + tok) * NINP + colbase + 16 * (s & 3) + 8 * hh);
         const bf16x8 a0 = *(const GAS bf16x8*)(w1t + 16 * s), a1 = *(const GAS bf16x8*)(w1t + (size_t)32 * 2048 + 16 * s);
         hT[0] = MFMA32(a0, bfr, hT[0]); hT[1] = MFMA32(a1, bfr, hT[1]); }
-    v4u w2f[2][2][2];
-    if (wave == 0) {
-#pragma unroll
-        for (int n2t = 0; n2t < 2; ++n2t)
-#pragma unroll
-            for (int nt = 0; nt < 2; ++nt)
-#pragma unroll
-                for (int s2 = 0; s2 < 2; ++s2) { const bf16* wp = W2T + (size_t)kv * 64 * 64 + (size_t)(32 * n2t + cl) * 64 + 32 * nt + 16 * s2 + 4 * hh;
-                    const v2u lo = *(const GAS v2u*)wp, hi = *(const GAS v2u*)(wp + 8); v4u a; a.x = lo.x; a.y = lo.y; a.z = hi.x; a.w = hi.y; w2f[n2t][nt][s2] = a; } }
     LAS float* part = (LAS float*)lds;
 #pragma unroll
     for (int nt = 0; nt < 2; ++nt)
@@ -1220,7 +1212,9 @@
 #pragma unroll
             for (int nt = 0; nt < 2; ++nt)
 #pragma unroll
-                for (int s2 = 0; s2 < 2; ++s2) oT[n2t] = MFMA32(__builtin_bit_cast(bf16x8, w2f[n2t][nt][s2]), xf[nt][s2], oT[n2t]);
+                for (int s2 = 0; s2 < 2; ++s2) { const bf16* wp = W2T + (size_t)kv * 64 * 64 + (size_t)(32 * n2t + cl) * 64 + 32 * nt + 16 * s2 + 4 * hh;
+                    const v2u lo = *(const v2u*)wp, hi = *(const v2u*)(wp + 8); v4u a; a.x = lo.x; a.y = lo.y; a.z = hi.x; a.w = hi.y;
+                    oT[n2t] = MFMA32(__builtin_bit_cast(bf16x8, a), xf[nt][s2], oT[n2t]); }
         if (kv == 0) store_ot<2>(KC + ((size_t)((0 * BATCH + b) * 2 + g) * 256 + 32 * ct + cl) * 64, oT, 1.f, hh);
         else { bf16* vb = (bf16*)(VCB + (size_t)((b * 2 + g) * 8 + ct) * 4096) + vtb_pos_of_key(cl);
 #pragma unroll
@@ -1258,7 +1252,7 @@
     const bf16* qb = PROJ + row * NINP + C_NSAQ + (4 * g) * 64 + 8 * hh;
     float mh[4], ih[4];
 #pragma unroll
-    for (int jh = 0; jh < 4; ++jh) { CmpSel f; f.slope2 = exp2f(-(float)(4 * g + jh + 1)) * LOG2E; f.tq = tq; f.ncv = ncv;
+    for (int jh = 0; jh < 4; ++jh) { CmpSel f; f.slope2 = __builtin_amdgcn_exp2f(-(float)(4 * g + jh + 1)) * LOG2E; f.tq = tq; f.ncv = ncv;
         bf16x8 qf[4]; load_qfrag(qb + jh * 64, qf);
         float m = NEG_BIG, l = 0.f;
 #pragma unroll 1
@@ -1282,7 +1276,7 @@
         for (int r = 0; r < 16; ++r) acc[r] = 0.f;
         if (T < ntile) {
 #pragma unroll
-            for (int jh = 0; jh < 4; ++jh) { CmpSel f; f.slope2 = exp2f(-(float)(4 * g + jh + 1)) * LOG2E; f.tq = tq; f.ncv = ncv;
+            for (int jh = 0; jh < 4; ++jh) { CmpSel f; f.slope2 = __builtin_amdgcn_exp2f(-(float)(4 * g + jh + 1)) * LOG2E; f.tq = tq; f.ncv = ncv;
                 bf16x8 qf[4]; load_qfrag(qb + jh * 64, qf); f32x16 s; qk_tile(qf, kb + (size_t)(32 * T) * 64, s);
 #pragma unroll
                 for (int r = 0; r < 16; ++r) acc[r] = fmaf(__builtin_amdgcn_exp2f(f(s[r], 32 * T + (r & 3) + 8 * (r >> 2) + 4 * hh, r) - mh[jh]), ih[jh], acc[r]);
@@ -1341,7 +1335,7 @@
         const GAS v4u* src = (const GAS v4u*)(KC + (size_t)((0 * BATCH + b) * 2 + g) * 256 * 64);
         for (int i = tid; i < nrow * 8; i += NWAVES * 64) { const int rw = i >> 3, c = i & 7; *(LAS v4u*)(kl + rw * 128 + ((c ^ ((rw >> 1) & 7)) << 4)) = src[i]; } }
     const int fk = q * 128 + ((hh ^ ((q >> 1) & 7)) << 4);
-    CmpSel f; f.slope2 = exp2f(-(float)(4 * g + jh + 1)) * LOG2E; f.tq = tq; f.ncv = ncv;
+    CmpSel f; f.slope2 = __builtin_amdgcn_exp2f(-(float)(4 * g + jh + 1)) * LOG2E; f.tq = tq; f.ncv = ncv;
     bf16x8 qf[4]; load_qfrag(PROJ + row * NINP + C_NSAQ + (4 * g + jh) * 64 + 8 * hh, qf);
     __syncthreads();
     float m = NEG_BIG, l = 0.f;
@@ -1500,7 +1494,7 @@
 }
 __device__ __forceinline__ void dif_coop(const bf16* PROJ, const unsigned char* VTB, bf16* O, float lam, const float* subg, float oscale, int bh, int c, LAS unsigned char* sbuf, int tid) {
     const int wave = tid >> 6, lane = tid & 63, b = bh >> 2, hd = bh & 3, q = lane & 31, hh = lane >> 5, mp = wave >> 2, qt = 4 * c + (wave & 3), tq = 32 * qt + q; const size_t row = (size_t)b * SEQ + tq;
-    AlibiCausal f; f.setup(exp2f(-2.f * (float)(hd + 1)) * LOG2E, hh); f.tq = tq; f.t0 = 32 * qt;
+    AlibiCausal f; f.setup(__builtin_amdgcn_exp2f(-2.f * (float)(hd + 1)) * LOG2E, hh); f.tq = tq; f.t0 = 32 * qt;
     bf16x8 qf[4]; load_qfrag(PROJ + row * NINP + C_DIFQ + hd * 128 + mp * 64 + 8 * hh, qf);
     f32x16 o[4]; zero_ot<4>(o); float m = NEG_BIG, l = 0.f;
     const bf16* kc = PROJ + (size_t)b * SEQ * NINP + C_DIFK + hd * 128;
@@ -1557,9 +1551,9 @@
             for (;;) { WG_DRAW(0, q); if (it >= 32) break;
                 unsigned char* ws = ARG_WS(); int tid = threadIdx.x; asm volatile("" : "+v"(tid));
                 const float* lamv = ARG_IN(A_LAM) + (size_t)layer * 4 * 64;
-                const float lam_init = 0.8f - 0.6f * expf(-0.3f * (float)layer);
+                const float lam_init = 0.8f - 0.6f * __builtin_amdgcn_exp2f(-0.3f * 1.4426950408889634f * (float)layer);
                 const float sa = wave_sum(lamv[lane] * lamv[64 + lane]), sb = wave_sum(lamv[128 + lane] * lamv[192 + lane]);
-                const float lam = expf(sa) - expf(sb) + lam_init;
+                const float lam = __builtin_amdgcn_exp2f(1.4426950408889634f * sa) - __builtin_amdgcn_exp2f(1.4426950408889634f * sb) + lam_init;
                 dif_coop(WSP(bf16, WS_PROJ), ws + WS_VTB, WSP(bf16, WS_O), lam, ARG_IN(A_SUBG) + (size_t)layer * 128, 1.f - lam_init, q, 31 - it, lds, tid); } } }
     if ((ATTM & 1) && PK(1)) {
 #pragma unroll 1
@@ -1587,6 +1581,14 @@
             for (;;) { WV_DRAW(4, q, 4); if (it >= I_LAYER / 8) break; unsigned char* ws = ARG_WS();
 #pragma unroll 1
                 for (int k = it; k < it + 4 && k < I_LAYER / 8; ++k) conv_item(ARG_IN(A_WIN), ARG_IN(A_WOUT), ARG_IN(A_WGATE), ARG_IN(A_WUP), ARG_IN(A_WDOWN), ws, layer + 1, q * (I_LAYER / 8) + k, lds + wave * 16384, fresh_lane()); } } }
+    if (!(ATTM & 32) && PK(16) && layer == 0) {
+        constexpr int I_REST = I_GU + I_D; static_assert(I_REST % 8 == 0, "");
+#pragma unroll 1
+        for (int qq = 0; qq < 8; ++qq) { const int q = ((int)(xb_xcc_id() & 7u) + qq) & 7;
+            for (;;) { int it = 0; if (__builtin_amdgcn_mbcnt_hi(~0u, __builtin_amdgcn_mbcnt_lo(~0u, 0u)) == 0u) it = (int)__hip_atomic_fetch_add((gu32*)(ARG_WS() + WS_CTL) + CW_XQ + (((DEPTH * 5 + 4) * 8 + q) * 2 + rep) * 16, 4u, RLX_AGENT);
+                it = __builtin_amdgcn_readfirstlane(it); if (it >= I_REST / 8) break; unsigned char* ws = ARG_WS();
+#pragma unroll 1
+                for (int k = it; k < it + 4 && k < I_REST / 8; ++k) conv_item(ARG_IN(A_WIN), ARG_IN(A_WOUT), ARG_IN(A_WGATE), ARG_IN(A_WUP), ARG_IN(A_WDOWN), ws, 0, I_IN + I_OUT + q * (I_REST / 8) + k, lds + wave * 16384, fresh_lane()); } } }
 #undef WV_DRAW
 }
 static_assert(I_LAYER % 8 == 0, "conversion items split evenly over the 8 queues");
```

Measured after the change: 4.471 ms. -2.0%, faster.
